# Kernel optimization log

Hardware: AMD Instinct MI355X
Metric: run time of the kernel (lower is better)

## Reference

```python
"""Hybrid conditioned autoregressive decoder trunk (DEPTH layers + final RMSNorm).
Each layer:
  token-mixing sub-layer: adaLN-modulated RMSNorm -> ONE combined input projection whose columns
    are partitioned into [MoBA q | k | v | gMLP u | gMLP v | branch gate A | branch gate B];
    branch A = MoBA block-sparse causal attention (NoPE), branch B = chunked causal gMLP spatial gating;
    each branch projected to D_MODEL, merged by per-channel sigmoid gates, ONE output projection,
    adaLN gate, residual add.
  channel-mixing sub-layer: adaLN-modulated RMSNorm -> gated MLP with causal depthwise conv (width 3)
    between up-projection and activation, adaLN gate, residual add.
Inputs: x (BATCH, SEQ, D_MODEL) f32, c (BATCH, D_MODEL) f32, per-layer weights stacked on a leading DEPTH axis.
Output: (BATCH, SEQ, D_MODEL).
"""
import jax
import jax.numpy as jnp
from jax import lax

D_MODEL = 1024
BATCH = 8
SEQ = 2048
DEPTH = 4

N_ATTN_HEADS = 8
HEAD_DIM = 64
ATTN_WIDTH = N_ATTN_HEADS * HEAD_DIM
MOBA_BLOCK = 256
MOBA_TOPK = 3
MOBA_Q_BLOCK = 64
N_SGU_GROUPS = 8
SGU_GROUP_DIM = 64
SGU_WIDTH = N_SGU_GROUPS * SGU_GROUP_DIM
SGU_CHUNK = 128
D_FF = 2816
CONV_WIDTH = 3
N_MOD = 6
EPS = 1e-6
IN_WIDTH = 3 * ATTN_WIDTH + 2 * SGU_WIDTH + 2 * D_MODEL


def rms_norm(x, g):
    xf = x.astype(jnp.float32)
    y = xf * lax.rsqrt(jnp.mean(xf * xf, axis=-1, keepdims=True) + EPS)
    return (y * g.astype(jnp.float32)).astype(x.dtype)


def modulate(h, shift, scale):
    return h * (1 + scale[:, None, :]) + shift[:, None, :]


def moba_attention(q, k, v):
    b, s, h, dh = q.shape
    s_pad = -(-s // MOBA_BLOCK) * MOBA_BLOCK
    pad = ((0, 0), (0, s_pad - s), (0, 0), (0, 0))
    nb = s_pad // MOBA_BLOCK
    q = jnp.pad(q * dh ** -0.5, pad).transpose(0, 2, 1, 3)
    kb = jnp.pad(k, pad).transpose(0, 2, 1, 3).reshape(b, h, nb, MOBA_BLOCK, dh)
    vb = jnp.pad(v, pad).transpose(0, 2, 1, 3).reshape(b, h, nb, MOBA_BLOCK, dh)
    topk = min(MOBA_TOPK, nb)
    k_mean = jnp.mean(kb.astype(jnp.float32), axis=3)
    route = jnp.einsum('bhsd,bhnd->bhsn', q.astype(jnp.float32), k_mean)
    q_block = jnp.arange(s_pad) // MOBA_BLOCK
    fully_past = jnp.arange(nb)[None, :] < q_block[:, None]
    route = jnp.where(fully_past, route, -jnp.inf)
    _, sel = lax.top_k(route, topk)
    nq = s_pad // MOBA_Q_BLOCK
    q_c = q.reshape(b, h, nq, MOBA_Q_BLOCK, dh).transpose(2, 0, 1, 3, 4)
    sel_c = sel.reshape(b, h, nq, MOBA_Q_BLOCK, topk).transpose(2, 0, 1, 3, 4)
    bi = jnp.arange(b)[:, None, None, None]
    hi = jnp.arange(h)[None, :, None, None]

    def query_block(args):
        ci, qc, selc = args
        pos_q = ci * MOBA_Q_BLOCK + jnp.arange(MOBA_Q_BLOCK)
        blk = (ci * MOBA_Q_BLOCK) // MOBA_BLOCK
        k_sel = kb[bi, hi, selc]
        v_sel = vb[bi, hi, selc]
        s_sel = jnp.einsum('bhqd,bhqnkd->bhqnk', qc, k_sel).astype(jnp.float32)
        valid = jnp.arange(topk)[None, :] < (pos_q // MOBA_BLOCK)[:, None]
        s_sel = jnp.where(valid[None, None, :, :, None], s_sel, -jnp.inf)
        k_own = lax.dynamic_index_in_dim(kb, blk, axis=2, keepdims=False)
        v_own = lax.dynamic_index_in_dim(vb, blk, axis=2, keepdims=False)
        s_own = jnp.einsum('bhqd,bhkd->bhqk', qc, k_own).astype(jnp.float32)
        pos_k = blk * MOBA_BLOCK + jnp.arange(MOBA_BLOCK)
        s_own = jnp.where(pos_k[None, :] <= pos_q[:, None], s_own, -jnp.inf)
        scores = jnp.concatenate(
            [s_sel.reshape(b, h, MOBA_Q_BLOCK, topk * MOBA_BLOCK), s_own], axis=-1)
        p = jax.nn.softmax(scores, axis=-1).astype(v.dtype)
        p_sel = p[..., :topk * MOBA_BLOCK].reshape(b, h, MOBA_Q_BLOCK, topk, MOBA_BLOCK)
        p_own = p[..., topk * MOBA_BLOCK:]
        return (jnp.einsum('bhqnk,bhqnkd->bhqd', p_sel, v_sel)
                + jnp.einsum('bhqk,bhkd->bhqd', p_own, v_own))

    out = lax.map(query_block, (jnp.arange(nq), q_c, sel_c))
    out = out.transpose(1, 0, 3, 2, 4).reshape(b, s_pad, h * dh)
    return out[:, :s]


def spatial_gating(u, v, g_v, w_s, b_s):
    b, s, _ = v.shape
    v = rms_norm(v, g_v).reshape(b, s // SGU_CHUNK, SGU_CHUNK, N_SGU_GROUPS, SGU_GROUP_DIM)
    causal = jnp.tril(jnp.ones((SGU_CHUNK, SGU_CHUNK), dtype=bool))
    w = jnp.where(causal[None], w_s, 0)
    mixed = jnp.einsum('gij,bnjgc->bnigc', w, v) + b_s.T[None, None, :, :, None]
    return u * mixed.reshape(b, s, SGU_WIDTH)


def causal_dwconv(h, w, bias):
    s = h.shape[1]
    hp = jnp.pad(h, ((0, 0), (CONV_WIDTH - 1, 0), (0, 0)))
    out = bias + w[CONV_WIDTH - 1] * h
    for i in range(CONV_WIDTH - 1):
        out = out + w[i] * hp[:, i:i + s]
    return out


def setup_inputs(seed: int = 0) -> dict:
    key = jax.random.key(seed)
    ks = jax.random.split(key, 18)

    def nrm(k, shape, scale):
        return jax.random.normal(k, shape, jnp.float32) * scale

    L = DEPTH
    return {
        'x': nrm(ks[0], (BATCH, SEQ, D_MODEL), 1.0),
        'c': nrm(ks[1], (BATCH, D_MODEL), 1.0),
        'w_mod': nrm(ks[2], (L, D_MODEL, N_MOD * D_MODEL), 0.5 * D_MODEL ** -0.5),
        'b_mod': nrm(ks[3], (L, N_MOD * D_MODEL), 0.02),
        'g_mix': 1.0 + nrm(ks[4], (L, D_MODEL), 0.05),
        'w_in': nrm(ks[5], (L, D_MODEL, IN_WIDTH), D_MODEL ** -0.5),
        'g_sgu': 1.0 + nrm(ks[6], (L, SGU_WIDTH), 0.05),
        'w_sgu_s': nrm(ks[7], (L, N_SGU_GROUPS, SGU_CHUNK, SGU_CHUNK), SGU_CHUNK ** -0.5),
        'b_sgu_s': 1.0 + nrm(ks[8], (L, N_SGU_GROUPS, SGU_CHUNK), 0.1),
        'w_attn_br': nrm(ks[9], (L, ATTN_WIDTH, D_MODEL), ATTN_WIDTH ** -0.5),
        'w_sgu_br': nrm(ks[10], (L, SGU_WIDTH, D_MODEL), SGU_WIDTH ** -0.5),
        'w_out': nrm(ks[11], (L, D_MODEL, D_MODEL), D_MODEL ** -0.5),
        'g_ffn': 1.0 + nrm(ks[12], (L, D_MODEL), 0.05),
        'w_up': nrm(ks[13], (L, D_MODEL, 2 * D_FF), D_MODEL ** -0.5),
        'w_conv': nrm(ks[14], (L, CONV_WIDTH, 2 * D_FF), CONV_WIDTH ** -0.5),
        'b_conv': nrm(ks[15], (L, 2 * D_FF), 0.02),
        'w_down': nrm(ks[16], (L, D_FF, D_MODEL), D_FF ** -0.5),
        'g_final': 1.0 + nrm(ks[17], (D_MODEL,), 0.05),
    }


def reference(x, c, w_mod, b_mod, g_mix, w_in, g_sgu, w_sgu_s, b_sgu_s, w_attn_br,
              w_sgu_br, w_out, g_ffn, w_up, w_conv, b_conv, w_down, g_final):
    b, s, _ = x.shape
    a3 = 3 * ATTN_WIDTH
    splits = [ATTN_WIDTH, 2 * ATTN_WIDTH, a3, a3 + SGU_WIDTH, a3 + 2 * SGU_WIDTH,
              a3 + 2 * SGU_WIDTH + D_MODEL]
    c_act = jax.nn.silu(c)
    for l in range(DEPTH):
        mod = c_act @ w_mod[l] + b_mod[l]
        shift_m, scale_m, gate_m, shift_f, scale_f, gate_f = jnp.split(mod, N_MOD, axis=-1)

        h = modulate(rms_norm(x, g_mix[l]), shift_m, scale_m)
        q, k, v, u, vs, gate_a, gate_s = jnp.split(h @ w_in[l], splits, axis=-1)
        head_shape = (b, s, N_ATTN_HEADS, HEAD_DIM)
        y_attn = moba_attention(q.reshape(head_shape), k.reshape(head_shape),
                                v.reshape(head_shape)) @ w_attn_br[l]
        y_sgu = spatial_gating(jax.nn.gelu(u), jax.nn.gelu(vs), g_sgu[l],
                               w_sgu_s[l], b_sgu_s[l]) @ w_sgu_br[l]
        merged = jax.nn.sigmoid(gate_a) * y_attn + jax.nn.sigmoid(gate_s) * y_sgu
        x = x + gate_m[:, None, :] * (merged @ w_out[l])

        h = modulate(rms_norm(x, g_ffn[l]), shift_f, scale_f)
        act, lin = jnp.split(causal_dwconv(h @ w_up[l], w_conv[l], b_conv[l]), 2, axis=-1)
        x = x + gate_f[:, None, :] * ((jax.nn.silu(act) * lin) @ w_down[l])
    return rms_norm(x, g_final)
```

## Files before the change

kernel.hip:

```cpp
#include <hip/hip_runtime.h>
#include <hip/hip_cooperative_groups.h>
#include <hip/hip_bf16.h>
#include <cstdio>
#include <cstdint>
#include <cmath>
namespace cg = cooperative_groups;
namespace pg8 {
#define PG8_LAS __attribute__((address_space(3)))
typedef unsigned short bf16_t;
typedef short bf16x8 __attribute__((ext_vector_type(8)));
typedef float f32x4 __attribute__((ext_vector_type(4)));
typedef unsigned u32x4 __attribute__((ext_vector_type(4)));
constexpr int BM = 256, BK = 64, HALF = 128, HTB = HALF * BK * 2  , STAGE_BYTES = 8 * HTB, NXCD = 8, WGM = 8;

__host__ __device__ __forceinline__ int lds_byte(int r, int c) { const int st = (r >> 4) * 2 + (c >> 5), rr = r & 15, cc = c & 31, ob = rr * 64 + cc * 2; return st * 1024 + (ob ^ (((ob >> 9) & 1) << 5)); }
__host__ __device__ __forceinline__ void stage_rc(int b, int& R, int& C) { const int st = b / 1024, sb = b % 1024, swz = sb ^ (((sb >> 9) & 1) << 5); R = (st >> 1) * 16 + swz / 64; C = (st & 1) * 32 + (swz % 64) / 2; }
__host__ __device__ __forceinline__ int perm32(int rho) { const int n = rho >> 4, i = rho & 15; return 8 * (i >> 2) + 4 * n + (i & 3); }

struct Unit { int pm, pn; };
struct Gemm { const bf16_t* A; const bf16_t* Bt; int M, N, K, lda; };

struct StaticOrder {
    int nM, nN, nwg, G, c;
    __host__ __device__ void init(int M, int N, int G_, int c_) { nM = M / BM; nN = N / BM; nwg = nM * nN; G = G_; c = c_; }
    __host__ __device__ bool next(int i, Unit& u) const {
        const long L = (long)i * G + c; if (L >= nwg) return false;
        int wgid = (int)L; { const int q = nwg / NXCD, r = nwg % NXCD, xcd = wgid % NXCD, off = wgid / NXCD; wgid = (xcd < r ? xcd * (q + 1) : r * (q + 1) + (xcd - r) * q) + off; }
        const int nig = WGM * nN, gid = wgid / nig, fm = gid * WGM, gsz = (nM - fm) < WGM ? (nM - fm) : WGM;
        u.pm = fm + ((wgid % nig) % gsz); u.pn = (wgid % nig) / gsz; return true;
    }
    __device__ __forceinline__ void a_ready(const Unit&) const {}
    __device__ __forceinline__ void done(const Unit&) const {}
};

__device__ __forceinline__ unsigned cvt_pk_bf16(float lo, float hi) { unsigned r; asm volatile("v_cvt_pk_bf16_f32 %0, %1, %2" : "=v"(r) : "v"(lo), "v"(hi)); return r; }
typedef float f32x2 __attribute__((ext_vector_type(2)));
__device__ __forceinline__ float fast_sigmoid(float x) { return __builtin_amdgcn_rcpf(1.0f + __builtin_amdgcn_exp2f(-1.4426950408889634f * x)); }
__device__ __forceinline__ float gelu_tanh(float x) { const float z2 = 1.5957691216057308f * (x + 0.044715f * x * x * x); return x * fast_sigmoid(z2); }
__device__ __forceinline__ float bf_lo(unsigned w) { return __uint_as_float(w << 16); }
__device__ __forceinline__ float bf_hi(unsigned w) { return __uint_as_float(w & 0xffff0000u); }
constexpr float QSCALE = 0.125f * 1.4426950408889634f;

struct EpiIn {
    static constexpr bool PERM = true, AFTER_DRAIN = false;
    bf16_t* P; float* kms;
    __device__ __forceinline__ void operator()(const f32x4 (&acc)[2][2][4][2], const Unit& u, int wr, int wc, int fr, int fq) const {
        const int pn = u.pn;
        const int row0 = u.pm * BM + wr * 64 + fr, col0 = pn * BM + wc * 32 + 8 * fq;
        f32x4 ks[2][2];
#pragma unroll
        for (int a = 0; a < 2; ++a)
#pragma unroll
            for (int b = 0; b < 2; ++b) ks[a][b] = (f32x4){0.f, 0.f, 0.f, 0.f};
#pragma unroll
        for (int ai = 0; ai < 2; ++ai)
#pragma unroll
            for (int m = 0; m < 4; ++m) { bf16_t* rowp = P + (size_t)(row0 + ai * HALF + m * 16) * 4608 + col0;
#pragma unroll
                for (int bj = 0; bj < 2; ++bj) { f32x4 v0 = acc[ai][bj][m][0], v1 = acc[ai][bj][m][1];
                    if (pn < 2) { v0 = v0 * QSCALE; v1 = v1 * QSCALE; }
                    else if (pn < 4) { ks[bj][0] += v0; ks[bj][1] += v1; }
                    else if (pn < 6) { }
                    else if (pn < 10) {
#pragma unroll
                        for (int i = 0; i < 4; ++i) { v0[i] = gelu_tanh(v0[i]); v1[i] = gelu_tanh(v1[i]); } }
                    else {
#pragma unroll
                        for (int i = 0; i < 4; ++i) { v0[i] = fast_sigmoid(v0[i]); v1[i] = fast_sigmoid(v1[i]); } }
                    u32x4 w; w.x = cvt_pk_bf16(v0[0], v0[1]); w.y = cvt_pk_bf16(v0[2], v0[3]); w.z = cvt_pk_bf16(v1[0], v1[1]); w.w = cvt_pk_bf16(v1[2], v1[3]);
                    *(u32x4*)(rowp + bj * HALF) = w; } }
        if (pn >= 2 && pn < 4) {
            const int b = u.pm >> 3, blk = u.pm & 7;
#pragma unroll
            for (int bj = 0; bj < 2; ++bj)
#pragma unroll
                for (int n = 0; n < 2; ++n)
#pragma unroll
                    for (int i = 0; i < 4; ++i) { float s = ks[bj][n][i];
                        s += __shfl_xor(s, 1); s += __shfl_xor(s, 2); s += __shfl_xor(s, 4); s += __shfl_xor(s, 8);
                        if (fr == 0) { const int kc = (pn - 2) * 256 + bj * 128 + wc * 32 + 8 * fq + 4 * n + i; const int h = kc >> 6, d = kc & 63;
                            kms[(size_t)wr * 32768 + ((size_t)((b * 8 + h) * 8 + blk)) * 64 + d] = s; } }
        }
    }
};

struct EpiBranch {
    static constexpr bool PERM = true, AFTER_DRAIN = false;
    const bf16_t* Gt; bf16_t* Mg; int accum;
    __device__ __forceinline__ void operator()(const f32x4 (&acc)[2][2][4][2], const Unit& u, int wr, int wc, int fr, int fq) const {
        const int row0 = u.pm * BM + wr * 64 + fr, col0 = u.pn * BM + wc * 32 + 8 * fq;
#pragma unroll
        for (int ai = 0; ai < 2; ++ai)
#pragma unroll
            for (int m = 0; m < 4; ++m) { const size_t row = (size_t)(row0 + ai * HALF + m * 16);
#pragma unroll
                for (int bj = 0; bj < 2; ++bj) { const int col = col0 + bj * HALF;
                    const u32x4 g = *(const u32x4*)(Gt + row * 4608 + col);
                    const f32x4 a0 = acc[ai][bj][m][0], a1 = acc[ai][bj][m][1];
                    float o0 = bf_lo(g.x) * a0[0], o1 = bf_hi(g.x) * a0[1], o2 = bf_lo(g.y) * a0[2], o3 = bf_hi(g.y) * a0[3];
                    float o4 = bf_lo(g.z) * a1[0], o5 = bf_hi(g.z) * a1[1], o6 = bf_lo(g.w) * a1[2], o7 = bf_hi(g.w) * a1[3];
                    bf16_t* mp = Mg + row * 1024 + col;
                    if (accum) { const u32x4 p = *(const u32x4*)mp;
                        o0 += bf_lo(p.x); o1 += bf_hi(p.x); o2 += bf_lo(p.y); o3 += bf_hi(p.y); o4 += bf_lo(p.z); o5 += bf_hi(p.z); o6 += bf_lo(p.w); o7 += bf_hi(p.w); }
                    u32x4 w; w.x = cvt_pk_bf16(o0, o1); w.y = cvt_pk_bf16(o2, o3); w.z = cvt_pk_bf16(o4, o5); w.w = cvt_pk_bf16(o6, o7);
                    *(u32x4*)mp = w; } }
    }
};

struct EpiRes {
    static constexpr bool PERM = false, AFTER_DRAIN = false;
    const float* base; float* out; const float* gate;
    __device__ __forceinline__ void operator()(const f32x4 (&acc)[2][2][4][2], const Unit& u, int wr, int wc, int fr, int fq) const {
        const float* gp = gate + (size_t)(u.pm >> 3) * 6144;
        const int col0 = u.pn * BM + wc * 32 + 4 * fq;
#pragma unroll
        for (int bj = 0; bj < 2; ++bj)
#pragma unroll
            for (int n = 0; n < 2; ++n) { const int c = col0 + bj * HALF + n * 16; const f32x4 g4 = *(const f32x4*)(gp + c);
#pragma unroll
                for (int ai = 0; ai < 2; ++ai)
#pragma unroll
                    for (int m = 0; m < 4; ++m) { const size_t off = (size_t)(u.pm * BM + ai * HALF + wr * 64 + m * 16 + fr) * 1024 + c;
                        const f32x4 bs = *(const f32x4*)(base + off); *(f32x4*)(out + off) = bs + g4 * acc[ai][bj][m][n]; } }
    }
};

struct EpiPlain {
    static constexpr bool PERM = true, AFTER_DRAIN = false;
    bf16_t* O; int ldc;
    __device__ __forceinline__ void operator()(const f32x4 (&acc)[2][2][4][2], const Unit& u, int wr, int wc, int fr, int fq) const {
        const int row0 = u.pm * BM + wr * 64 + fr, col0 = u.pn * BM + wc * 32 + 8 * fq;
#pragma unroll
        for (int ai = 0; ai < 2; ++ai)
#pragma unroll
            for (int m = 0; m < 4; ++m) { bf16_t* rowp = O + (size_t)(row0 + ai * HALF + m * 16) * ldc + col0;
#pragma unroll
                for (int bj = 0; bj < 2; ++bj) { const f32x4 v0 = acc[ai][bj][m][0], v1 = acc[ai][bj][m][1];
                    u32x4 w; w.x = cvt_pk_bf16(v0[0], v0[1]); w.y = cvt_pk_bf16(v0[2], v0[3]); w.z = cvt_pk_bf16(v1[0], v1[1]); w.w = cvt_pk_bf16(v1[2], v1[3]);
                    *(u32x4*)(rowp + bj * HALF) = w; } }
    }
};
template <class Epi, class Sched, bool ALIGN_EPI = false, bool SP2 = false>
__device__ __forceinline__ void gemm_phase(PG8_LAS unsigned char* lds, const Gemm g, const Sched& S, const Epi& E) {
    int tid_l = threadIdx.x; asm volatile("" : "+v"(tid_l)); const int tid = tid_l, wid = __builtin_amdgcn_readfirstlane(tid >> 6), lane = tid & 63, wr = wid >> 2, wc = wid & 3, fr = lane & 15, fq = lane >> 4;
    const int K = g.K, nt = K / BK, lda = g.lda;
    unsigned voffA[2], voffB[2];
#pragma unroll
    for (int i = 0; i < 2; ++i) { int R, C; stage_rc(tid * 16 + i * 8192, R, C); const int Rb = Epi::PERM ? ((R & ~31) + perm32(R & 31)) : R;
        voffA[i] = (unsigned)(R * lda + C) * 2u; voffB[i] = (unsigned)(Rb * K + C) * 2u; }
    const size_t kstep = (size_t)(BK * 2);
    const size_t hstep = (size_t)HALF * K * 2;
    const size_t tstep = 2 * hstep; const size_t hstepA = (size_t)HALF * lda * 2, tstepA = 2 * hstepA;
    const unsigned ldsw = (unsigned)wid * 1024u;
    const int aoff = lds_byte(wr * 64 + fr, fq * 8), boff = lds_byte(wc * 32 + fr, fq * 8);
#define PG8_SA(b, h) (((b) * 2 + (h)) * HTB)
#define PG8_SB(b, h) ((4 + (b) * 2 + (h)) * HTB)
#define PG8_STAGE(bufoff, gbase, voff) do { _Pragma("unroll") for (int _i = 0; _i < 2; ++_i) \
        __builtin_amdgcn_global_load_lds((const unsigned*)((const char*)(gbase) + (voff)[_i]), (PG8_LAS unsigned*)(lds + (bufoff) + ldsw + _i * 8192), 16, 0, 0); } while (0)
#define PG8_LDA(dst, b, h) do { _Pragma("unroll") for (int m = 0; m < 4; ++m) _Pragma("unroll") for (int k = 0; k < 2; ++k) dst[m][k] = *(const PG8_LAS bf16x8*)(lds + PG8_SA(b, h) + aoff + m * 2048 + k * 1024); } while (0)
#define PG8_LDB(dst, b, h) do { _Pragma("unroll") for (int n = 0; n < 2; ++n) _Pragma("unroll") for (int k = 0; k < 2; ++k) dst[n][k] = *(const PG8_LAS bf16x8*)(lds + PG8_SB(b, h) + boff + n * 2048 + k * 1024); } while (0)
#define PG8_MMA(ai, bj, At, Bt) do { __builtin_amdgcn_s_setprio(1); _Pragma("unroll") for (int m = 0; m < 4; ++m) _Pragma("unroll") for (int n = 0; n < 2; ++n) _Pragma("unroll") for (int k = 0; k < 2; ++k) \
        acc[ai][bj][m][n] = __builtin_amdgcn_mfma_f32_16x16x32_bf16(Bt[n][k], At[m][k], acc[ai][bj][m][n], 0, 0, 0); __builtin_amdgcn_s_setprio(0); } while (0)
#define PG8_WAIT_V(n) asm volatile("s_waitcnt vmcnt(" #n ")" ::: "memory")
#define PG8_WAIT_L(n) asm volatile("s_waitcnt lgkmcnt(" #n ")" ::: "memory")
#define PG8_BAR __builtin_amdgcn_s_barrier()
#define PG8_SCHED __builtin_amdgcn_sched_barrier(0)
    Unit cur, nxt; int ui = 0;
    if (!S.next(0, cur)) return;
    f32x4 acc[2][2][4][2];
#pragma unroll
    for (int a = 0; a < 2; ++a)
#pragma unroll
        for (int b = 0; b < 2; ++b)
#pragma unroll
            for (int m = 0; m < 4; ++m)
#pragma unroll
                for (int n = 0; n < 2; ++n) acc[a][b][m][n] = (f32x4){0.f, 0.f, 0.f, 0.f};
    bf16x8 At[4][2], B0[2][2], B1[2][2];
    const char* cA = (const char*)g.A + (size_t)cur.pm * tstepA; const char* cB = (const char*)g.Bt + (size_t)cur.pn * tstep;
    S.a_ready(cur);
    if constexpr (SP2) {
        PG8_STAGE(PG8_SB(0, 0), cB, voffB); PG8_STAGE(PG8_SB(0, 1), cB + hstep, voffB); PG8_STAGE(PG8_SA(0, 0), cA, voffA); PG8_STAGE(PG8_SA(0, 1), cA + hstepA, voffA);
        if (wr == 1) PG8_BAR;
        PG8_WAIT_V(2); PG8_BAR;
        PG8_STAGE(PG8_SB(1, 0), cB + kstep, voffB); PG8_STAGE(PG8_SA(1, 0), cA + kstep, voffA); PG8_STAGE(PG8_SB(1, 1), cB + hstep + kstep, voffB);
        PG8_WAIT_V(6); PG8_BAR;
    } else {
        PG8_STAGE(PG8_SB(0, 0), cB, voffB); PG8_STAGE(PG8_SA(0, 0), cA, voffA); PG8_STAGE(PG8_SB(0, 1), cB + hstep, voffB); PG8_STAGE(PG8_SA(0, 1), cA + hstepA, voffA);
        if (wr == 1) PG8_BAR;
        PG8_WAIT_V(4); PG8_BAR;
        PG8_STAGE(PG8_SB(1, 0), cB + kstep, voffB); PG8_STAGE(PG8_SA(1, 0), cA + kstep, voffA); PG8_STAGE(PG8_SB(1, 1), cB + hstep + kstep, voffB);
        PG8_WAIT_V(6); PG8_BAR;
    }
    for (;;) {
        const bool has_next = S.next(ui + 1, nxt);
        const char* nA = has_next ? (const char*)g.A + (size_t)nxt.pm * tstepA : cA; const char* nB = has_next ? (const char*)g.Bt + (size_t)nxt.pn * tstep : cB;
        for (int t = 0; t < nt; t += 2) {
            const bool last = (t == nt - 2);
            const char* a1 = cA + (size_t)(t + 1) * kstep;
            const char* a2 = last ? nA : cA + (size_t)(t + 2) * kstep; const char* b2 = last ? nB : cB + (size_t)(t + 2) * kstep;
            const char* a3 = a2 + kstep; const char* b3 = b2 + kstep;
            if (last && has_next) S.a_ready(nxt);
            if constexpr (SP2) {
            PG8_LDB(B0, 0, 0); PG8_LDB(B1, 0, 1); PG8_SCHED; PG8_LDA(At, 0, 0); PG8_STAGE(PG8_SA(1, 1), a1 + hstepA, voffA);
            PG8_WAIT_V(8); PG8_WAIT_L(0); PG8_BAR; PG8_MMA(0, 0, At, B0); PG8_MMA(0, 1, At, B1); PG8_BAR; PG8_SCHED;
            PG8_LDA(At, 0, 1); PG8_STAGE(PG8_SB(0, 0), b2, voffB); PG8_STAGE(PG8_SB(0, 1), b2 + hstep, voffB); PG8_STAGE(PG8_SA(0, 0), a2, voffA);
            PG8_WAIT_V(8); PG8_WAIT_L(0); PG8_BAR; PG8_MMA(1, 0, At, B0); PG8_MMA(1, 1, At, B1); PG8_BAR; PG8_SCHED;
            PG8_LDB(B0, 1, 0); PG8_LDB(B1, 1, 1); PG8_SCHED; PG8_LDA(At, 1, 0); PG8_STAGE(PG8_SA(0, 1), a2 + hstepA, voffA);
            PG8_WAIT_V(8); PG8_WAIT_L(0); PG8_BAR; PG8_MMA(0, 0, At, B0); PG8_MMA(0, 1, At, B1); PG8_BAR; PG8_SCHED;
            PG8_LDA(At, 1, 1); PG8_STAGE(PG8_SB(1, 0), b3, voffB); PG8_STAGE(PG8_SB(1, 1), b3 + hstep, voffB); PG8_STAGE(PG8_SA(1, 0), a3, voffA);
            PG8_WAIT_V(8); PG8_WAIT_L(0); PG8_BAR; PG8_MMA(1, 0, At, B0); PG8_MMA(1, 1, At, B1); PG8_BAR; PG8_SCHED;
            } else {
            PG8_LDB(B0, 0, 0); PG8_SCHED; PG8_LDA(At, 0, 0); PG8_STAGE(PG8_SA(1, 1), a1 + hstepA, voffA);
            PG8_WAIT_L(8); PG8_BAR; PG8_WAIT_L(0); PG8_MMA(0, 0, At, B0); PG8_BAR; PG8_SCHED;
            PG8_LDB(B1, 0, 1); PG8_STAGE(PG8_SB(0, 0), b2, voffB);
            PG8_BAR; PG8_WAIT_L(0); PG8_MMA(0, 1, At, B1); PG8_BAR;
            PG8_LDA(At, 0, 1); PG8_STAGE(PG8_SA(0, 0), a2, voffA);
            PG8_BAR; PG8_WAIT_L(0); PG8_MMA(1, 0, At, B0); PG8_BAR; PG8_SCHED;
            PG8_STAGE(PG8_SB(0, 1), b2 + hstep, voffB);
            PG8_WAIT_V(6); PG8_BAR; PG8_MMA(1, 1, At, B1); PG8_BAR;
            PG8_LDB(B0, 1, 0); PG8_SCHED; PG8_LDA(At, 1, 0); PG8_STAGE(PG8_SA(0, 1), a2 + hstepA, voffA);
            PG8_WAIT_L(8); PG8_BAR; PG8_WAIT_L(0); PG8_MMA(0, 0, At, B0); PG8_BAR; PG8_SCHED;
            PG8_LDB(B1, 1, 1); PG8_STAGE(PG8_SB(1, 0), b3, voffB);
            PG8_BAR; PG8_WAIT_L(0); PG8_MMA(0, 1, At, B1); PG8_BAR;
            PG8_LDA(At, 1, 1); PG8_STAGE(PG8_SA(1, 0), a3, voffA);
            PG8_BAR; PG8_WAIT_L(0); PG8_MMA(1, 0, At, B0); PG8_BAR; PG8_SCHED;
            PG8_STAGE(PG8_SB(1, 1), b3 + hstep, voffB);
            PG8_WAIT_V(6); PG8_BAR; PG8_MMA(1, 1, At, B1); PG8_BAR;
            }
        }
        if constexpr (ALIGN_EPI) { if (wr == 0) PG8_BAR; }
        if constexpr (!Epi::AFTER_DRAIN) { E(acc, cur, wr, wc, fr, fq); S.done(cur); }
        if (!has_next) break;
#pragma unroll
        for (int a = 0; a < 2; ++a)
#pragma unroll
            for (int b = 0; b < 2; ++b)
#pragma unroll
                for (int m = 0; m < 4; ++m)
#pragma unroll
                    for (int n = 0; n < 2; ++n) acc[a][b][m][n] = (f32x4){0.f, 0.f, 0.f, 0.f};
        cur = nxt; cA = nA; cB = nB; ++ui;
        if constexpr (ALIGN_EPI) { if (wr == 1) PG8_BAR; }
    }
    PG8_WAIT_V(0);
    if constexpr (!ALIGN_EPI) { if (wr == 0) PG8_BAR; }
    PG8_BAR;
    if constexpr (Epi::AFTER_DRAIN) { E.fused(acc, cur, wr, wc, fr, fq, lds, wid, lane); S.done(cur); }
#undef PG8_SA
#undef PG8_SB
#undef PG8_STAGE
#undef PG8_LDA
#undef PG8_LDB
#undef PG8_MMA
#undef PG8_WAIT_V
#undef PG8_WAIT_L
#undef PG8_BAR
#undef PG8_SCHED
}
}

namespace attn_body {
using bf16=__hip_bfloat16;
using bf16x8=__attribute__((ext_vector_type(8)))short;
using s16x4=__attribute__((ext_vector_type(4)))short;
using f32x16=__attribute__((ext_vector_type(16)))float;
using u32x4=__attribute__((ext_vector_type(4)))unsigned;
using f32x4v=__attribute__((ext_vector_type(4)))float;
__device__ __forceinline__ float bf2f(short v){return __uint_as_float(((unsigned)(unsigned short)v)<<16);}
constexpr int BATCH=8,NHEAD=8,SEQ=2048,D=64,DM=4608;
constexpr int NW=8,QBLK=32,QB=QBLK*NW,KVBLK=64,NQB=SEQ/QB;
constexpr int ATTN_PITCH=DM, ATTN_UNIT_ROWS=QB;
__device__ __forceinline__ int crow(int r,int hi){return (r&3)+8*(r>>2)+4*hi;}
#define SBAR() __builtin_amdgcn_sched_barrier(0)
__device__ __forceinline__ void cmask(f32x16&p0,f32x16&p1,int jb,int qrel,int hi){
  const float NEG=-INFINITY; int kb=64*jb+4*hi;
  #pragma unroll
  for(int r=0;r<16;++r){int kv=kb+(r&3)+8*(r>>2); if(kv>qrel)p0[r]=NEG; if(kv+32>qrel)p1[r]=NEG;}
}

constexpr int NSLOT=3, SLOTB=8192;
constexpr int LDS_K=0, LDS_V=NSLOT*SLOTB, LDS_WS=2*NSLOT*SLOTB, LDS_OST=LDS_WS+NW*64*4, LDS_BYTES=LDS_OST+NW*4096;
constexpr float C2=0.125f*1.4426950408889634f;
__device__ __forceinline__ void glds16(const void*gsrc,unsigned lds_dst){unsigned keep;
  asm volatile("s_mov_b32 %0, m0\n\ts_mov_b32 m0, %2\n\ts_nop 0\n\tglobal_load_lds_dwordx4 %1, off\n\ts_mov_b32 m0, %0":"=&s"(keep):"v"(gsrc),"s"(lds_dst):"memory");}
__device__ __forceinline__ float max3f(float a,float b,float c){float r;asm("v_max3_f32 %0, %1, %2, %3":"=v"(r):"v"(a),"v"(b),"v"(c));return r;}
__device__ __forceinline__ float max2f(float a,float b){float r;asm("v_max_f32_e32 %0, %1, %2":"=v"(r):"v"(a),"v"(b));return r;}
__device__ __forceinline__ float fadd_s(float a,float b){float r;asm("v_add_f32_e32 %0, %1, %2":"=v"(r):"v"(a),"v"(b));return r;}
__device__ __forceinline__ float fsub_s(float a,float b){float r;asm("v_sub_f32_e32 %0, %1, %2":"=v"(r):"v"(a),"v"(b));return r;}
typedef float f32x2_t __attribute__((ext_vector_type(2))); typedef __bf16 bf16x2_t __attribute__((ext_vector_type(2)));
__device__ __forceinline__ unsigned cvtpk_s(float lo,float hi){f32x2_t v={lo,hi};bf16x2_t b=__builtin_convertvector(v,bf16x2_t);return __builtin_bit_cast(unsigned,b);}
#define WAIT_BAR(N) asm volatile("s_waitcnt vmcnt(" #N ") lgkmcnt(0)\n\ts_barrier":::"memory")

__device__ __forceinline__ void qkt(f32x16&p0,f32x16&p1,const char*Kslot,const bf16x8*qr,const f32x16&negm,int r32,int hi){
  const char*kb=Kslot+hi*1024+r32*16;
  #pragma unroll
  for(int d0=0;d0<4;++d0){
    const bf16x8 b0=*reinterpret_cast<const bf16x8*>(kb+d0*2048);
    const bf16x8 b1=*reinterpret_cast<const bf16x8*>(kb+d0*2048+512);
    if(d0==0){p0=__builtin_amdgcn_mfma_f32_32x32x16_bf16(b0,qr[0],negm,0,0,0);p1=__builtin_amdgcn_mfma_f32_32x32x16_bf16(b1,qr[0],negm,0,0,0);}
    else{p0=__builtin_amdgcn_mfma_f32_32x32x16_bf16(b0,qr[d0],p0,0,0,0);p1=__builtin_amdgcn_mfma_f32_32x32x16_bf16(b1,qr[d0],p1,0,0,0);}}
}
typedef __attribute__((address_space(3))) const char* lds_cptr;
typedef short v4i16_t __attribute__((ext_vector_type(4)));
__device__ __forceinline__ void kload8(bf16x8*kf,lds_cptr kp){
  kf[0]=*(const __attribute__((address_space(3))) bf16x8*)(kp);      kf[1]=*(const __attribute__((address_space(3))) bf16x8*)(kp+512);
  kf[2]=*(const __attribute__((address_space(3))) bf16x8*)(kp+2048); kf[3]=*(const __attribute__((address_space(3))) bf16x8*)(kp+2560);
  kf[4]=*(const __attribute__((address_space(3))) bf16x8*)(kp+4096); kf[5]=*(const __attribute__((address_space(3))) bf16x8*)(kp+4608);
  kf[6]=*(const __attribute__((address_space(3))) bf16x8*)(kp+6144); kf[7]=*(const __attribute__((address_space(3))) bf16x8*)(kp+6656);
}
__device__ __forceinline__ void kload2(bf16x8*kf,lds_cptr kp,int j){ kf[2*j]=*(const __attribute__((address_space(3))) bf16x8*)(kp+j*2048); kf[2*j+1]=*(const __attribute__((address_space(3))) bf16x8*)(kp+j*2048+512); }
__device__ __forceinline__ s16x4 vtr(lds_cptr p){ return __builtin_bit_cast(s16x4,__builtin_amdgcn_ds_read_tr16_b64_v4i16((__attribute__((address_space(3))) v4i16_t*)p)); }
__device__ __forceinline__ float rowmax(const f32x16&p0,const f32x16&p1){
  float a=max3f(p0[0],p0[1],p1[0]),b=max3f(p0[2],p0[3],p1[1]);a=max3f(a,p1[2],p1[3]);
  #pragma unroll
  for(int r=4;r<16;r+=4){a=max3f(a,p0[r],p0[r+1]);b=max3f(b,p0[r+2],p0[r+3]);a=max3f(a,p1[r],p1[r+1]);b=max3f(b,p1[r+2],p1[r+3]);}
  const float m=max2f(a,b);
  auto rr=__builtin_amdgcn_permlane32_swap(__float_as_uint(m),__float_as_uint(m),false,false);
  return max2f(__uint_as_float(rr[0]),__uint_as_float(rr[1]));
}
__device__ __forceinline__ void pv(f32x16*o,int vb,bf16x8 pa0,bf16x8 pa1,bf16x8 pa2,bf16x8 pa3){
  #pragma unroll
  for(int d0=0;d0<2;++d0){s16x4 lo[4],hi[4];
    #pragma unroll
    for(int ks=0;ks<4;++ks){
      asm volatile("ds_read_b64_tr_b16 %0,%1 offset:%c2":"=&v"(lo[ks]):"v"(vb),"i"(d0*4096+ks*1024):"memory");
      asm volatile("ds_read_b64_tr_b16 %0,%1 offset:%c2":"=&v"(hi[ks]):"v"(vb),"i"(d0*4096+ks*1024+512):"memory");}
    asm volatile("s_waitcnt lgkmcnt(0)":::"memory");SBAR();
    #define PK(k) (bf16x8){lo[k][0],lo[k][1],lo[k][2],lo[k][3],hi[k][0],hi[k][1],hi[k][2],hi[k][3]}
    o[d0]=__builtin_amdgcn_mfma_f32_32x32x16_bf16(pa0,PK(0),o[d0],0,0,0);
    o[d0]=__builtin_amdgcn_mfma_f32_32x32x16_bf16(pa1,PK(1),o[d0],0,0,0);
    o[d0]=__builtin_amdgcn_mfma_f32_32x32x16_bf16(pa2,PK(2),o[d0],0,0,0);
    o[d0]=__builtin_amdgcn_mfma_f32_32x32x16_bf16(pa3,PK(3),o[d0],0,0,0);
    #undef PK
  }
}

#ifndef ATTN_STORE16
#define ATTN_STORE16(p,v) (*(u32x4*)(p)=(v))
#endif
template<int THRL> __device__ __forceinline__ void attn_unit(int b,int h,int qb,const bf16*Q,const bf16*__restrict__ K,const bf16*__restrict__ V,bf16*O,const float*km,char*shm){
  int tid_l=threadIdx.x; asm volatile("":"+v"(tid_l)); const int tid=tid_l,lane=tid&63,r32=lane&31,hi=lane>>5; const int wid=__builtin_amdgcn_readfirstlane(tid>>6);
  const long rowbase=(long)b*SEQ; const int q0=qb*QB;
  const bf16*Qw=Q+(rowbase+q0+wid*QBLK)*DM+h*D;
  const bf16*Kh=K+rowbase*DM+h*D,*Vh=V+rowbase*DM+h*D;
  const unsigned lds0=(unsigned)(uintptr_t)shm;
  float*wsf=(float*)(shm+LDS_WS)+wid*64;
  const bf16*ksrc=Kh+(long)lane*DM+wid*8;
  const bf16*vsrc=Vh+(long)(16*(wid&3)+(lane>>2))*DM+(wid>>2)*32+(lane&3)*8;
  const unsigned kdst=lds0+LDS_K+wid*1024, vdst=lds0+LDS_V+wid*1024;
  #define DMA_K(t,slot) glds16(ksrc+(long)(t)*KVBLK*DM,(unsigned)__builtin_amdgcn_readfirstlane(kdst+(slot)))
  #define DMA_V(t,slot) glds16(vsrc+(long)(t)*KVBLK*DM,(unsigned)__builtin_amdgcn_readfirstlane(vdst+(slot)))
  const int vb0=(int)(lds0+LDS_V)+((lane>>4)&1)*32+(lane&3)*8+(4*hi+((lane&15)>>2))*64;
  const char*Kbase=shm+LDS_K; bf16x8 kf[8];
  const lds_cptr shm3=(lds_cptr)shm; const lds_cptr kp0=shm3+LDS_K+hi*1024+r32*16; const lds_cptr vp0=shm3+LDS_V+((lane>>4)&1)*32+(lane&3)*8+(4*hi+((lane&15)>>2))*64;
  const int NT=(q0+QB)/KVBLK;
  DMA_K(0,0);DMA_V(0,0);DMA_K(1,SLOTB);
  bf16x8 qr[4];
  #pragma unroll
  for(int d0=0;d0<4;++d0)qr[d0]=*reinterpret_cast<const bf16x8*>(&Qw[(long)r32*DM+d0*16+hi*8]);

  unsigned sel=(1u<<qb)-1u;
  if(qb>3){
    float rt[7];
    #pragma unroll
    for(int j=0;j<7;++j){ float pr=-INFINITY;
      if(j<qb){ const float*kp=km+j*64+8*hi; float s=0.f;
        #pragma unroll
        for(int d0=0;d0<4;++d0){ const f32x4v ka=*(const f32x4v*)(kp+16*d0)+*(const f32x4v*)(kp+32768+16*d0), kb2=*(const f32x4v*)(kp+16*d0+4)+*(const f32x4v*)(kp+32768+16*d0+4);
          s+=bf2f(qr[d0][0])*ka[0]+bf2f(qr[d0][1])*ka[1]+bf2f(qr[d0][2])*ka[2]+bf2f(qr[d0][3])*ka[3]+bf2f(qr[d0][4])*kb2[0]+bf2f(qr[d0][5])*kb2[1]+bf2f(qr[d0][6])*kb2[2]+bf2f(qr[d0][7])*kb2[3]; }
        s+=__shfl_xor(s,32); pr=s; }
      rt[j]=pr; }
    sel=0u;
    #pragma unroll
    for(int j=0;j<7;++j){ int rank=0;
      #pragma unroll
      for(int i=0;i<7;++i){ if(i!=j) rank+=((rt[i]>rt[j])||((rt[i]==rt[j])&&(i<j)))?1:0; }
      if(j<qb&&rank<3) sel|=(1u<<j); }
  }
  const float NEGB=-16384.f;
  float mhat=0.f,l_reg=0.f;f32x16 o[2];o[0]=f32x16{};o[1]=f32x16{};f32x16 negm=f32x16{};asm volatile("":"+v"(negm));
  const int qrel=wid*QBLK+r32;
  #define CMASK(P0,P1,t) do{int jb_=(t)-(NT-4); if(jb_>=0)cmask(P0,P1,jb_,qrel,hi); else if(!((sel>>((t)>>2))&1u)){ _Pragma("unroll") for(int r_=0;r_<16;++r_){P0[r_]=NEGB;P1[r_]=NEGB;} } }while(0)
  bool resc=false;
  #define START(P0,P1) do{ const float rm=rowmax(P0,P1); resc=false; \
    { const float dl=rm; mhat=fadd_s(mhat,dl); \
      _Pragma("unroll") for(int r=0;r<16;++r){P0[r]=fsub_s(P0[r],dl);P1[r]=fsub_s(P1[r],dl);} \
      _Pragma("unroll") for(int r=0;r<16;++r)negm[r]=-mhat; asm volatile("":"+v"(negm)); } \
    _Pragma("unroll") for(int r=0;r<16;++r)P0[r]=__builtin_amdgcn_exp2f(P0[r]); }while(0)
  #define RESC() do{ if(resc){ asm volatile("s_waitcnt lgkmcnt(0)":::"memory"); \
      _Pragma("unroll") for(int d_=0;d_<2;++d_) _Pragma("unroll") for(int r=0;r<16;++r)o[d_][r]*=wsf[crow(r,hi)]; } }while(0)
  f32x16 pA0,pA1,pB0,pB1;
  int sl_prev=0,sl_cur=0,sl_next=SLOTB;
  #define ROT() do{sl_prev=sl_cur;sl_cur=sl_next;sl_next=(sl_next==(NSLOT-1)*SLOTB)?0:sl_next+SLOTB;}while(0)
  DMA_K(2,2*SLOTB);
  WAIT_BAR(3);
  qkt(pA0,pA1,Kbase,qr,negm,r32,hi);asm volatile("s_nop 15\n\ts_nop 7":"+v"(pA0),"+v"(pA1));CMASK(pA0,pA1,0);
  START(pA0,pA1);
  _Pragma("unroll") for(int r=0;r<16;++r)pA1[r]=__builtin_amdgcn_exp2f(pA1[r]);
  WAIT_BAR(0);
  DMA_K(3,0);DMA_V(1,SLOTB);
  ROT();
  kload8(kf,kp0+sl_cur);
  WAIT_BAR(2);
  s16x4 vlo[8],vhi[8]; u32x4 pw0,pw1,pw2,pw3;
  #define PKW(P,B) cvtpk_s(P[B],P[B+1])
  #define PAF(k) __builtin_bit_cast(bf16x8,pw##k)
  #define VFR(i) (bf16x8){vlo[i][0],vlo[i][1],vlo[i][2],vlo[i][3],vhi[i][0],vhi[i][1],vhi[i][2],vhi[i][3]}
  #define PIN(x) asm volatile("":"+v"(x))
  #define MX3(a,b,c) __builtin_fmaxf(__builtin_fmaxf((a),(b)),(c))
  #define GAPA(MF,A0,A1,A2,A3,W0,W1,PW) do{ MF; sacc+=A0; sacc+=A1; sacc+=A2; sacc+=A3; PIN(sacc); W0; W1; PIN(PW); SBAR(); }while(0)
  #define EX(v) __builtin_amdgcn_exp2f(v)
  #define GAPB(MF,X,B) do{ MF; X[B]=EX(X[B]); X[B+1]=EX(X[B+1]); X[B+2]=EX(X[B+2]); X[B+3]=EX(X[B+3]); PIN(X); SBAR(); }while(0)
  #define VRD(i) do{ vlo[i]=vtr(vp_+(((i)>>2)*4096+((i)&3)*1024)); vhi[i]=vtr(vp_+(((i)>>2)*4096+((i)&3)*1024+512)); }while(0)
  #define KRD(G,j) do{ if(G){ kload2(kf,kp0+sl_next,j); SBAR(); } }while(0)
  #define STEP(C0,C1,P0,P1,t,GK,GV,GL) do{ SBAR(); \
    const lds_cptr vp_=vp0+sl_prev; \
    VRD(0); SBAR(); float sacc=(P0[0]+P0[1]); \
    GAPA(C0=__builtin_amdgcn_mfma_f32_32x32x16_bf16(kf[0],qr[0],negm,0,0,0), P0[2],P0[3],P0[4],P0[5],     pw0[0]=PKW(P0,0), pw0[1]=PKW(P0,2), pw0); \
    VRD(4); SBAR(); GAPA(C1=__builtin_amdgcn_mfma_f32_32x32x16_bf16(kf[1],qr[0],negm,0,0,0), P0[6],P0[7],P0[8],P0[9],     pw0[2]=PKW(P0,4), pw0[3]=PKW(P0,6), pw0); \
    VRD(1); SBAR(); GAPA(C0=__builtin_amdgcn_mfma_f32_32x32x16_bf16(kf[2],qr[1],C0,0,0,0),   P0[10],P0[11],P0[12],P0[13], pw1[0]=PKW(P0,8), pw1[1]=PKW(P0,10), pw1); \
    VRD(5); SBAR(); GAPA(C1=__builtin_amdgcn_mfma_f32_32x32x16_bf16(kf[3],qr[1],C1,0,0,0),   P0[14],P0[15],P1[0],P1[1],   pw1[2]=PKW(P0,12),pw1[3]=PKW(P0,14), pw1); \
    VRD(2); SBAR(); GAPA(C0=__builtin_amdgcn_mfma_f32_32x32x16_bf16(kf[4],qr[2],C0,0,0,0),   P1[2],P1[3],P1[4],P1[5],     pw2[0]=PKW(P1,0), pw2[1]=PKW(P1,2), pw2); \
    VRD(6); SBAR(); GAPA(C1=__builtin_amdgcn_mfma_f32_32x32x16_bf16(kf[5],qr[2],C1,0,0,0),   P1[6],P1[7],P1[8],P1[9],     pw2[2]=PKW(P1,4), pw2[3]=PKW(P1,6), pw2); \
    VRD(3); SBAR(); GAPA(C0=__builtin_amdgcn_mfma_f32_32x32x16_bf16(kf[6],qr[3],C0,0,0,0),   P1[10],P1[11],P1[12],P1[13], pw3[0]=PKW(P1,8), pw3[1]=PKW(P1,10), pw3); \
    VRD(7); SBAR(); GAPA(C1=__builtin_amdgcn_mfma_f32_32x32x16_bf16(kf[7],qr[3],C1,0,0,0),   P1[14],P1[15],0.f,0.f,       pw3[2]=PKW(P1,12),pw3[3]=PKW(P1,14), pw3); \
    l_reg+=sacc; \
    if(GK){DMA_K((t)+3,sl_cur);} if(GV){DMA_V((t)+1,sl_next);} \
    CMASK(C0,C1,t); \
    { float a=MX3(C0[0],C0[1],C1[0]),b=MX3(C0[2],C0[3],C1[1]); a=MX3(a,C1[2],C1[3]); \
      _Pragma("unroll") for(int r=4;r<16;r+=4){a=MX3(a,C0[r],C0[r+1]);b=MX3(b,C0[r+2],C0[r+3]);a=MX3(a,C1[r],C1[r+1]);b=MX3(b,C1[r+2],C1[r+3]);} \
      float rm=__builtin_fmaxf(a,b); { auto rr=__builtin_amdgcn_permlane32_swap(__float_as_uint(rm),__float_as_uint(rm),false,false); rm=__builtin_fmaxf(__uint_as_float(rr[0]),__uint_as_float(rr[1])); } \
      resc=false; \
      if(__builtin_expect(__any(rm>(float)THRL),0)){ const float dl=__builtin_fmaxf(rm,0.f); mhat+=dl; \
        _Pragma("unroll") for(int r=0;r<16;++r){C0[r]-=dl;C1[r]-=dl;} \
        _Pragma("unroll") for(int r=0;r<16;++r)negm[r]=-mhat; asm volatile("":"+v"(negm)); \
        const float f=__builtin_amdgcn_exp2f(-dl); l_reg*=f; if(hi==0)wsf[r32]=f; resc=true; } } \
    SBAR(); \
    GAPB(o[0]=__builtin_amdgcn_mfma_f32_32x32x16_bf16(PAF(0),VFR(0),o[0],0,0,0), C0,0); \
    GAPB(o[1]=__builtin_amdgcn_mfma_f32_32x32x16_bf16(PAF(0),VFR(4),o[1],0,0,0), C0,4); \
    KRD(GL,0); GAPB(o[0]=__builtin_amdgcn_mfma_f32_32x32x16_bf16(PAF(1),VFR(1),o[0],0,0,0), C0,8); \
    KRD(GL,1); GAPB(o[1]=__builtin_amdgcn_mfma_f32_32x32x16_bf16(PAF(1),VFR(5),o[1],0,0,0), C0,12); \
    KRD(GL,2); GAPB(o[0]=__builtin_amdgcn_mfma_f32_32x32x16_bf16(PAF(2),VFR(2),o[0],0,0,0), C1,0); \
    KRD(GL,3); GAPB(o[1]=__builtin_amdgcn_mfma_f32_32x32x16_bf16(PAF(2),VFR(6),o[1],0,0,0), C1,4); \
    GAPB(o[0]=__builtin_amdgcn_mfma_f32_32x32x16_bf16(PAF(3),VFR(3),o[0],0,0,0), C1,8); \
    GAPB(o[1]=__builtin_amdgcn_mfma_f32_32x32x16_bf16(PAF(3),VFR(7),o[1],0,0,0), C1,12); \
    }while(0)
  int t=1;
  for(;t+5<NT;t+=2){
    STEP(pB0,pB1,pA0,pA1,t,true,true,true);     WAIT_BAR(2); RESC(); ROT();
    STEP(pA0,pA1,pB0,pB1,t+1,true,true,true);   WAIT_BAR(2); RESC(); ROT();
  }
  #define ENDW(tt) do{ if((tt)+3<NT){WAIT_BAR(2);} else if((tt)+2<NT){WAIT_BAR(1);} else {WAIT_BAR(0);} }while(0)
  for(;t+1<NT;t+=2){
    STEP(pB0,pB1,pA0,pA1,t,(t+3<NT),(t+1<NT),(t+1<NT));       ENDW(t);   RESC(); ROT();
    STEP(pA0,pA1,pB0,pB1,t+1,(t+4<NT),(t+2<NT),(t+2<NT));     ENDW(t+1); RESC(); ROT();
  }
  STEP(pB0,pB1,pA0,pA1,NT-1,false,false,false); RESC();
  { float sacc=pB0[0]+pB0[1]; _Pragma("unroll") for(int r=2;r<16;++r)sacc+=pB0[r]; _Pragma("unroll") for(int r=0;r<16;++r)sacc+=pB1[r]; l_reg+=sacc;
    pw0=(u32x4){PKW(pB0,0),PKW(pB0,2),PKW(pB0,4),PKW(pB0,6)};pw1=(u32x4){PKW(pB0,8),PKW(pB0,10),PKW(pB0,12),PKW(pB0,14)};pw2=(u32x4){PKW(pB1,0),PKW(pB1,2),PKW(pB1,4),PKW(pB1,6)};pw3=(u32x4){PKW(pB1,8),PKW(pB1,10),PKW(pB1,12),PKW(pB1,14)};
    SBAR(); pv(o,vb0+sl_cur,PAF(0),PAF(1),PAF(2),PAF(3)); }
  #undef PKW
  #undef PAF
  #undef VFR
  #undef PIN
  #undef MX3
  #undef GAPA
  #undef GAPB
  #undef EX
  #undef VRD
  #undef KRD
  #undef STEP
  #undef ENDW
  {auto rr=__builtin_amdgcn_permlane32_swap(__float_as_uint(l_reg),__float_as_uint(l_reg),false,false);l_reg=__uint_as_float(rr[0])+__uint_as_float(rr[1]);}
  if(hi==0)wsf[32+r32]=l_reg;asm volatile("s_waitcnt lgkmcnt(0)":::"memory");
  float rli[16];
  #pragma unroll
  for(int r=0;r<16;++r)rli[r]=__builtin_amdgcn_rcpf(wsf[32+crow(r,hi)]);
  bf16*Ow=O+(rowbase+q0+wid*QBLK)*DM+h*D;
  { bf16*stg=(bf16*)(shm+LDS_OST)+wid*2048;
    #pragma unroll
    for(int r=0;r<16;++r){const int orow=crow(r,hi);
      #pragma unroll
      for(int d0=0;d0<2;++d0)stg[orow*64+d0*32+r32]=__float2bfloat16(o[d0][r]*rli[r]);}
    asm volatile("s_waitcnt lgkmcnt(0)":::"memory");
    #pragma unroll
    for(int i=0;i<4;++i){const int row=i*8+(lane>>3),ch=lane&7; const u32x4 v=*(const u32x4*)(stg+row*64+ch*8); ATTN_STORE16(Ow+(long)row*DM+ch*8,v);} }
  asm volatile("s_waitcnt lgkmcnt(0)\n\ts_barrier":::"memory");
  #undef DMA_K
  #undef DMA_V
  #undef CMASK
  #undef START
  #undef RESC
  #undef ROT
}
constexpr int ATTN_LDS_BYTES=LDS_BYTES;
#undef SBAR
#undef WAIT_BAR
}

#define GAS __attribute__((address_space(1)))
#define LAS __attribute__((address_space(3)))
typedef unsigned short bf16;
typedef unsigned v4u __attribute__((ext_vector_type(4)));
typedef unsigned v2u __attribute__((ext_vector_type(2)));
typedef float f32x4 __attribute__((ext_vector_type(4)));
typedef short bf16x8 __attribute__((ext_vector_type(8)));
#define LDS_WAIT() asm volatile("s_waitcnt lgkmcnt(0)" ::: "memory")
__device__ __forceinline__ unsigned f2bf(float f) { unsigned u = __builtin_bit_cast(unsigned, f); return (u + 0x7fffu + ((u >> 16) & 1u)) >> 16; }
__device__ __forceinline__ unsigned pk2(float lo, float hi) { return f2bf(lo) | (f2bf(hi) << 16); }

#ifndef PROBE
#define PROBE 0
#endif
constexpr int NWAVES = 8;
constexpr int DMODEL = 1024, NBATCH = 8, SEQL = 2048, MROWS = NBATCH * SEQL, NLAYER = 4;
constexpr int INW = 4608, DFF = 2816, UPW = 2 * DFF, NMODW = 6 * DMODEL;
constexpr int COL_Q = 0, COL_K = 512, COL_V = 1024, COL_U = 1536, COL_VS = 2048, COL_GA = 2560, COL_GS = 3584;
constexpr float RMS_EPS = 1e-6f;

constexpr size_t MiB = 1u << 20;
constexpr size_t WS_MOD = 0, WS_BAR = 896 * 1024, WS_BAR_BYTES = 16384, WS_KMS = 1 * MiB;
constexpr size_t WS_WIN = 2 * MiB;
constexpr size_t WS_WA = 11 * MiB;
constexpr size_t WS_WS = 12 * MiB;
constexpr size_t WS_WO = 13 * MiB;
constexpr size_t WS_WUP = 15 * MiB;
constexpr size_t WS_WDN = 26 * MiB;
constexpr size_t WS_WSG = 31 * MiB + 512 * 1024;
constexpr size_t WS_R1 = 32 * MiB;
constexpr size_t WS_G = 208 * MiB;
constexpr size_t WS_H = WS_G, WS_MG = WS_G + 32 * MiB;
constexpr size_t WS_END = 296 * MiB;

constexpr int RING_BYTES = 131072;
constexpr int LDS_BYTES = 147456;
constexpr int LDS_MISC = RING_BYTES;

__device__ __forceinline__ float wave_sum(float v) {
#pragma unroll
    for (int o = 1; o < 64; o <<= 1) v += __shfl_xor(v, o);
    return v;
}

__device__ __forceinline__ void transpose_item(const float* W, int K, int N, bf16* WT, LAS float* scr, int item, int lane) {
    const int nblk = N / 32, kb = item / nblk, nb = item % nblk, k0 = 64 * kb, n0 = 32 * nb;
#pragma unroll 8
    for (int i = 0; i < 32; ++i) { const int kk = 2 * i + (lane >> 5); scr[kk * 33 + (lane & 31)] = W[(size_t)(k0 + kk) * N + n0 + (lane & 31)]; }
    LDS_WAIT(); asm volatile("" ::: "memory");
    const int c = lane & 7;
#pragma unroll
    for (int j = 0; j < 4; ++j) { const int n = (lane >> 3) + 8 * j; const LAS float* s = scr + (8 * c) * 33 + n;
        v4u o; o.x = pk2(s[0 * 33], s[1 * 33]); o.y = pk2(s[2 * 33], s[3 * 33]); o.z = pk2(s[4 * 33], s[5 * 33]); o.w = pk2(s[6 * 33], s[7 * 33]);
        *(v4u*)(WT + (size_t)(n0 + n) * K + k0 + 8 * c) = o; }
    LDS_WAIT(); asm volatile("" ::: "memory");
}

__device__ __forceinline__ void norm_mod_row(const float* xrow, const float* g, const float* sc, const float* sh, bf16* orow, int lane) {
    f32x4 v[4]; float s = 0.f;
#pragma unroll
    for (int j = 0; j < 4; ++j) { v[j] = *(const f32x4*)(xrow + 4 * lane + 256 * j); s += (v[j].x * v[j].x + v[j].y * v[j].y) + (v[j].z * v[j].z + v[j].w * v[j].w); }
    const float rstd = 1.0f / sqrtf(wave_sum(s) * (1.0f / DMODEL) + RMS_EPS);
#pragma unroll
    for (int j = 0; j < 4; ++j) { const int c = 4 * lane + 256 * j;
        const f32x4 g4 = *(const f32x4*)(g + c), s4 = *(const f32x4*)(sc + c), h4 = *(const f32x4*)(sh + c);
        const f32x4 y = (v[j] * rstd * g4) * (s4 + 1.0f) + h4;
        v2u o; o.x = pk2(y.x, y.y); o.y = pk2(y.z, y.w); *(v2u*)(orow + c) = o; }
}
__device__ __forceinline__ void norm_final_row(const float* xrow, const float* g, float* orow, int lane) {
    f32x4 v[4]; float s = 0.f;
#pragma unroll
    for (int j = 0; j < 4; ++j) { v[j] = *(const f32x4*)(xrow + 4 * lane + 256 * j); s += (v[j].x * v[j].x + v[j].y * v[j].y) + (v[j].z * v[j].z + v[j].w * v[j].w); }
    const float rstd = 1.0f / sqrtf(wave_sum(s) * (1.0f / DMODEL) + RMS_EPS);
#pragma unroll
    for (int j = 0; j < 4; ++j) { const int c = 4 * lane + 256 * j; const f32x4 g4 = *(const f32x4*)(g + c); *(f32x4*)(orow + c) = v[j] * rstd * g4; }
}

__device__ __forceinline__ void phase_mod(const float* c, const float* w_mod, float* modp, LAS float* cact, int tid, int lane, int gw, int NGW) {
    for (int i = tid; i < NBATCH * DMODEL; i += NWAVES * 64) { const float v = c[i]; cact[i] = v / (1.0f + __expf(-v)); }
    __syncthreads();
    for (int it = gw; it < 96 * 16; it += NGW) {
        const int cgp = it % 96, kc = it / 96, l = cgp / 24, n0 = (cgp % 24) * 256 + 4 * lane;
        const float* wp = w_mod + ((size_t)l * DMODEL + kc * 64) * NMODW + n0;
        f32x4 acc[8];
#pragma unroll
        for (int b = 0; b < 8; ++b) acc[b] = (f32x4){0.f, 0.f, 0.f, 0.f};
#pragma unroll 8
        for (int k = 0; k < 64; ++k) { const f32x4 w = *(const f32x4*)(wp + (size_t)k * NMODW);
#pragma unroll
            for (int b = 0; b < 8; ++b) acc[b] += w * cact[b * DMODEL + kc * 64 + k]; }
#pragma unroll
        for (int b = 0; b < 8; ++b) *(f32x4*)(modp + ((size_t)(kc * 32 + l * 8 + b)) * NMODW + n0) = acc[b];
    }
}

__device__ __forceinline__ void phase_mod_reduce(const float* modp, const float* b_mod, float* mod, int gtid, int NGT) {
    for (int i4 = gtid; i4 < NLAYER * 8 * NMODW / 4; i4 += NGT) { const int i = i4 * 4, lb = i / NMODW, n = i % NMODW, l = lb >> 3;
        f32x4 s = *(const f32x4*)(b_mod + (size_t)l * NMODW + n);
#pragma unroll
        for (int kc = 0; kc < 16; ++kc) s += *(const f32x4*)(modp + ((size_t)(kc * 32 + lb)) * NMODW + n);
        *(f32x4*)(mod + i) = s; }
}

__device__ __forceinline__ void sgu_unit(int unit, bf16* P, const float* g_sgu, const bf16* Wsm, const float* b_s, LAS unsigned char* lds, int tid, int lane, int wave) {
    const int ihalf = unit & 1, bc = unit >> 1;
    const size_t row0 = (size_t)bc * 128;
    const int jmax = ihalf ? 128 : 64;
    LAS float* rstd = (LAS float*)(lds + LDS_MISC);
    for (int tt = 0; tt < 16; ++tt) { const int tok = wave * 16 + tt;
        const v4u w = *(const v4u*)(P + (row0 + tok) * INW + COL_VS + 8 * lane);
        float s = 0.f;
#pragma unroll
        for (int i = 0; i < 4; ++i) { const float a = pg8::bf_lo(w[i]), b2 = pg8::bf_hi(w[i]); s += a * a + b2 * b2; }
        s = wave_sum(s);
        if (lane == 0) rstd[tok] = 1.0f / sqrtf(s * (1.0f / 512.0f) + RMS_EPS);
    }
    __syncthreads();
    const int g = wave;
    LAS unsigned char* vt = lds + g * 16384;
    { const int c0 = (lane & 7) * 8; float gs[8];
#pragma unroll
        for (int e = 0; e < 8; ++e) gs[e] = g_sgu[g * 64 + c0 + e];
        for (int it = 0; it < jmax / 8; ++it) { const int j = it * 8 + (lane >> 3);
            const v4u w = *(const v4u*)(P + (row0 + j) * INW + COL_VS + g * 64 + c0);
            const float r = rstd[j];
#pragma unroll
            for (int e = 0; e < 8; ++e) { const float x = (e & 1) ? pg8::bf_hi(w[e >> 1]) : pg8::bf_lo(w[e >> 1]); const int c = c0 + e;
                *(LAS unsigned short*)(vt + c * 256 + ((((j >> 3) ^ (c & 15)) << 4) | ((j & 7) * 2))) = (unsigned short)f2bf(x * r * gs[e]); }
        }
    }
    LDS_WAIT(); asm volatile("" ::: "memory");
    f32x4 acc[4][4];
#pragma unroll
    for (int a = 0; a < 4; ++a)
#pragma unroll
        for (int b = 0; b < 4; ++b) acc[a][b] = (f32x4){0.f, 0.f, 0.f, 0.f};
    const int l15 = lane & 15, kq = lane >> 4;
    const bf16* Wg = Wsm + (size_t)g * 128 * 128;
    for (int ks = 0; ks < jmax / 32; ++ks) {
        bf16x8 af[4];
#pragma unroll
        for (int ct = 0; ct < 4; ++ct) { const int c = ct * 16 + l15; af[ct] = *(const LAS bf16x8*)(vt + c * 256 + (((ks * 4 + kq) ^ (c & 15)) << 4)); }
#pragma unroll
        for (int it = 0; it < 4; ++it) { const int itg = ihalf * 4 + it;
            if (32 * ks <= 16 * itg + 15) {
                const bf16x8 bfr = *(const bf16x8*)(Wg + (size_t)(itg * 16 + l15) * 128 + ks * 32 + 8 * kq);
#pragma unroll
                for (int ct = 0; ct < 4; ++ct) acc[it][ct] = __builtin_amdgcn_mfma_f32_16x16x32_bf16(af[ct], bfr, acc[it][ct], 0, 0, 0);
            } }
    }
#pragma unroll
    for (int it = 0; it < 4; ++it) { const int i = (ihalf * 4 + it) * 16 + l15; const float bias = b_s[g * 128 + i];
#pragma unroll
        for (int ct = 0; ct < 4; ++ct) { bf16* up = P + (row0 + i) * INW + COL_U + g * 64 + ct * 16 + 4 * kq;
            const v2u uw = *(const v2u*)up; const f32x4 d = acc[it][ct];
            v2u o; o.x = pk2(pg8::bf_lo(uw.x) * (d[0] + bias), pg8::bf_hi(uw.x) * (d[1] + bias)); o.y = pk2(pg8::bf_lo(uw.y) * (d[2] + bias), pg8::bf_hi(uw.y) * (d[3] + bias));
            *(v2u*)up = o; } }
    __syncthreads();
}

__device__ __forceinline__ void phase_conv(const bf16* U, const float* w_conv, const float* b_conv, bf16* Gb, int gtid, int NGT) {
    for (int idx = gtid; idx < (MROWS / 16) * (DFF / 8); idx += NGT) {
        const int rc = idx / (DFF / 8), cc = idx % (DFF / 8), c0 = cc * 8, t0 = rc * 16;
        float w0[16], w1[16], w2[16], bb[16], p1[16], p2[16];
#pragma unroll
        for (int hsel = 0; hsel < 2; ++hsel)
#pragma unroll
            for (int q = 0; q < 2; ++q) { const int col = hsel * DFF + c0 + 4 * q;
                const f32x4 a = *(const f32x4*)(w_conv + col), b = *(const f32x4*)(w_conv + UPW + col), c = *(const f32x4*)(w_conv + 2 * UPW + col), d = *(const f32x4*)(b_conv + col);
#pragma unroll
                for (int i = 0; i < 4; ++i) { w0[hsel * 8 + q * 4 + i] = a[i]; w1[hsel * 8 + q * 4 + i] = b[i]; w2[hsel * 8 + q * 4 + i] = c[i]; bb[hsel * 8 + q * 4 + i] = d[i]; } }
        const bool first = (t0 & (SEQL - 1)) == 0;
#pragma unroll
        for (int hsel = 0; hsel < 2; ++hsel) {
            v4u a = (v4u){0u, 0u, 0u, 0u}, b = (v4u){0u, 0u, 0u, 0u};
            if (!first) { a = *(const v4u*)(U + (size_t)(t0 - 2) * UPW + hsel * DFF + c0); b = *(const v4u*)(U + (size_t)(t0 - 1) * UPW + hsel * DFF + c0); }
#pragma unroll
            for (int i = 0; i < 4; ++i) { p2[hsel * 8 + 2 * i] = pg8::bf_lo(a[i]); p2[hsel * 8 + 2 * i + 1] = pg8::bf_hi(a[i]); p1[hsel * 8 + 2 * i] = pg8::bf_lo(b[i]); p1[hsel * 8 + 2 * i + 1] = pg8::bf_hi(b[i]); }
        }
#pragma unroll 2
        for (int t = 0; t < 16; ++t) {
            const v4u ua = *(const v4u*)(U + (size_t)(t0 + t) * UPW + c0), ul = *(const v4u*)(U + (size_t)(t0 + t) * UPW + DFF + c0);
            float cur[16], o[8];
#pragma unroll
            for (int i = 0; i < 4; ++i) { cur[2 * i] = pg8::bf_lo(ua[i]); cur[2 * i + 1] = pg8::bf_hi(ua[i]); cur[8 + 2 * i] = pg8::bf_lo(ul[i]); cur[8 + 2 * i + 1] = pg8::bf_hi(ul[i]); }
#pragma unroll
            for (int i = 0; i < 8; ++i) {
                const float a = bb[i] + w2[i] * cur[i] + w1[i] * p1[i] + w0[i] * p2[i];
                const float li = bb[8 + i] + w2[8 + i] * cur[8 + i] + w1[8 + i] * p1[8 + i] + w0[8 + i] * p2[8 + i];
                o[i] = a * pg8::fast_sigmoid(a) * li; }
#pragma unroll
            for (int i = 0; i < 16; ++i) { p2[i] = p1[i]; p1[i] = cur[i]; }
            v4u w; w.x = pk2(o[0], o[1]); w.y = pk2(o[2], o[3]); w.z = pk2(o[4], o[5]); w.w = pk2(o[6], o[7]);
            *(v4u*)(Gb + (size_t)(t0 + t) * DFF + c0) = w;
        }
    }
}

#define RLX_AGENT __ATOMIC_RELAXED, __HIP_MEMORY_SCOPE_AGENT
#define XB_TMO      128
#define XB_XCNT(j)  (256  + 64 * (j))
#define XB_XSUB(j)  (1280 + 64 * (j))
#define XB_XGEN(j)  (2304 + 64 * (j))
#define XB_TOP      3328
#define XB_TOPGEN   3392
#define XCD_BAR_WORDS 3456
#define XB_SPIN_CAP (1u << 18)

__device__ __forceinline__ unsigned xb_ld(unsigned* p)              { return __hip_atomic_load(p, __ATOMIC_RELAXED, __HIP_MEMORY_SCOPE_AGENT); }
__device__ __forceinline__ unsigned xb_add(unsigned* p, unsigned v) { return __hip_atomic_fetch_add(p, v, __ATOMIC_RELAXED, __HIP_MEMORY_SCOPE_AGENT); }
__device__ __forceinline__ unsigned xb_xcc_id() { return (unsigned)__builtin_amdgcn_s_getreg((3 << 11) | 20) & 0xFu; }
#define XB_SPIN(cond, bar) do { unsigned _sp = 0; while (cond) { __builtin_amdgcn_s_sleep(1); \
    if ((++_sp & 255u) == 0u) { if (xb_ld(&(bar)[XB_TMO])) break; if (_sp > XB_SPIN_CAP) { atomicAdd(&(bar)[XB_TMO], 1u); break; } } } } while (0)

struct XcdBarrier {
    unsigned* bar; unsigned x;
    volatile LAS unsigned* st;
};

__device__ __forceinline__ XcdBarrier xcd_barrier_post(unsigned* bar, volatile LAS unsigned* st) {
    XcdBarrier b; b.bar = bar; b.x = xb_xcc_id(); b.st = st;
    if (threadIdx.x == 0) (void)xb_add(&bar[XB_XCNT(b.x)], 1u);
    return b;
}
__device__ __forceinline__ void xcd_barrier_complete(unsigned* bar, unsigned x, unsigned& nloc, unsigned& nx) {
    const unsigned G = gridDim.x * gridDim.y * gridDim.z;
    unsigned sum, cnt, mine, sp = 0u;
    for (;;) {
        sum = 0u; cnt = 0u; mine = 0u;
#pragma unroll
        for (unsigned j = 0; j < 16; ++j) { const unsigned c = xb_ld(&bar[XB_XCNT(j)]); sum += c; cnt += (c > 0u) ? 1u : 0u; mine = (j == x) ? c : mine; }
        if (sum == G) break;
        __builtin_amdgcn_s_sleep(1);
        if ((++sp & 255u) == 0u) { if (xb_ld(&bar[XB_TMO])) break; if (sp > XB_SPIN_CAP) { atomicAdd(&bar[XB_TMO], 1u); break; } }
    }
    nloc = mine > 0u ? mine : 1u; nx = cnt > 0u ? cnt : 1u;
}

__device__ __forceinline__ void xcd_barrier(const XcdBarrier& b) {
    asm volatile("s_waitcnt vmcnt(0)" ::: "memory");
    __syncthreads();
    if (threadIdx.x == 0) {
        unsigned* bar = b.bar;
        __builtin_amdgcn_s_waitcnt(0);
        unsigned nloc = b.st[0], nx = b.st[1];
        if (nloc == 0u) { xcd_barrier_complete(bar, b.x, nloc, nx); b.st[0] = nloc; b.st[1] = nx; }
        const unsigned old = xb_add(&bar[XB_XSUB(b.x)], 1u);
        const unsigned gen = old / nloc;
        if (old + 1u == (gen + 1u) * nloc) {
            __builtin_amdgcn_fence(__ATOMIC_RELEASE, "agent");
            asm volatile("s_waitcnt vmcnt(0)" ::: "memory");
            const unsigned og = xb_add(&bar[XB_TOP], 1u);
            const unsigned tg = og / nx;
            if (og + 1u == (tg + 1u) * nx) xb_add(&bar[XB_TOPGEN], 1u);
            else XB_SPIN(xb_ld(&bar[XB_TOPGEN]) == tg, bar);
            __builtin_amdgcn_fence(__ATOMIC_ACQUIRE, "agent");
            xb_add(&bar[XB_XGEN(b.x)], 1u);
            asm volatile("s_waitcnt vmcnt(0)" ::: "memory");
        } else {
            XB_SPIN(xb_ld(&bar[XB_XGEN(b.x)]) == gen, bar);
            __builtin_amdgcn_fence(__ATOMIC_ACQUIRE, "agent");
            asm volatile("s_waitcnt vmcnt(0)" ::: "memory");
        }
    }
    __syncthreads();
}

struct Args { const float* in[18]; float* out; unsigned char* ws; };
typedef __attribute__((address_space(4))) const char* kptr_t;
#define KA_INIT kptr_t ka_ = (kptr_t)__builtin_amdgcn_kernarg_segment_ptr(); asm volatile("" : "+s"(ka_));
#define ARG_IN(i) (*(const float* const __attribute__((address_space(4)))*)(ka_ + 8 * (i)))
#define ARG_OUT (*(float* const __attribute__((address_space(4)))*)(ka_ + 8 * 18))
#define ARG_WS (*(unsigned char* const __attribute__((address_space(4)))*)(ka_ + 8 * 19))
#define PHASE_IDS KA_INIT int tid = threadIdx.x; asm volatile("" : "+v"(tid)); const int lane = tid & 63, wave = __builtin_amdgcn_readfirstlane(tid >> 6), G = gridDim.x, NGW = G * NWAVES, gw = blockIdx.x * NWAVES + wave; \
    unsigned char* const ws = ARG_WS; (void)lane; (void)gw; (void)NGW; (void)ws;
#define GRID_SYNC() do { KA_INIT XcdBarrier xb_; xb_.bar = (unsigned*)(ARG_WS + WS_BAR); xb_.x = xb_xcc_id(); xb_.st = (volatile LAS unsigned*)((LAS unsigned char*)lds_raw + LDS_MISC + 1024); xcd_barrier(xb_); } while (0)

__global__ void __launch_bounds__(NWAVES * 64, 2) fwd_mega(Args args) {
    extern __shared__ __attribute__((aligned(16))) unsigned char lds_raw[];
    LAS unsigned char* lds = (LAS unsigned char*)lds_raw;
    if (args.ws == nullptr) { cg::grid_group grid = cg::this_grid(); grid.sync(); }
    {
        volatile LAS unsigned* xst = (volatile LAS unsigned*)(lds + LDS_MISC + 1024);
        if (threadIdx.x == 0) { xst[0] = 0u; xst[1] = 0u; }
        __syncthreads();
        (void)xcd_barrier_post((unsigned*)(args.ws + WS_BAR), xst);
    }
    { PHASE_IDS phase_mod(ARG_IN(1), ARG_IN(2), (float*)(ws + WS_R1), (LAS float*)lds, tid, lane, gw, NGW); }
    GRID_SYNC();
    { PHASE_IDS phase_mod_reduce((const float*)(ws + WS_R1), ARG_IN(3), (float*)(ws + WS_MOD), blockIdx.x * (NWAVES * 64) + tid, G * NWAVES * 64); }
    GRID_SYNC();

#pragma unroll 1
    for (int l = 0; l < NLAYER; ++l) {
        for (int rep_ = 0; rep_ < ((PROBE == 4) ? 2 : 1); ++rep_) {
            if (rep_) GRID_SYNC();
            PHASE_IDS
            LAS float* scr = (LAS float*)(lds + wave * 16384);
            const float* w_in = ARG_IN(5) + (size_t)l * DMODEL * INW; const float* w_a = ARG_IN(9) + (size_t)l * 512 * DMODEL; const float* w_s = ARG_IN(10) + (size_t)l * 512 * DMODEL;
            const float* w_o = ARG_IN(11) + (size_t)l * DMODEL * DMODEL; const float* w_up = ARG_IN(13) + (size_t)l * DMODEL * UPW; const float* w_dn = ARG_IN(16) + (size_t)l * DFF * DMODEL;
            constexpr int I_IN = (DMODEL / 64) * (INW / 32), I_A = (512 / 64) * (DMODEL / 32), I_O = (DMODEL / 64) * (DMODEL / 32), I_UP = (DMODEL / 64) * (UPW / 32), I_DN = (DFF / 64) * (DMODEL / 32);
            constexpr int NITEMS = I_IN + 2 * I_A + I_O + I_UP + I_DN;
            for (int it = gw; it < NITEMS; it += NGW) {
                int r = it;
                if (r < I_IN) { transpose_item(w_in, DMODEL, INW, (bf16*)(ws + WS_WIN), scr, r, lane); continue; } r -= I_IN;
                if (r < I_A) { transpose_item(w_a, 512, DMODEL, (bf16*)(ws + WS_WA), scr, r, lane); continue; } r -= I_A;
                if (r < I_A) { transpose_item(w_s, 512, DMODEL, (bf16*)(ws + WS_WS), scr, r, lane); continue; } r -= I_A;
                if (r < I_O) { transpose_item(w_o, DMODEL, DMODEL, (bf16*)(ws + WS_WO), scr, r, lane); continue; } r -= I_O;
                if (r < I_UP) { transpose_item(w_up, DMODEL, UPW, (bf16*)(ws + WS_WUP), scr, r, lane); continue; } r -= I_UP;
                transpose_item(w_dn, DFF, DMODEL, (bf16*)(ws + WS_WDN), scr, r, lane);
            }
            const float* wsg = ARG_IN(7) + (size_t)l * 8 * 128 * 128; bf16* Wsm = (bf16*)(ws + WS_WSG);
            for (int ch = blockIdx.x * (NWAVES * 64) + tid; ch < 8 * 128 * 16; ch += G * NWAVES * 64) {
                const int i = (ch >> 4) & 127, j0 = (ch & 15) * 8;
                const f32x4 a = *(const f32x4*)(wsg + (size_t)ch * 8), b = *(const f32x4*)(wsg + (size_t)ch * 8 + 4);
                float v[8] = {a[0], a[1], a[2], a[3], b[0], b[1], b[2], b[3]};
#pragma unroll
                for (int e = 0; e < 8; ++e) if (j0 + e > i) v[e] = 0.f;
                v4u o; o.x = pk2(v[0], v[1]); o.y = pk2(v[2], v[3]); o.z = pk2(v[4], v[5]); o.w = pk2(v[6], v[7]);
                *(v4u*)(Wsm + (size_t)ch * 8) = o;
            }
            const float* gmix = ARG_IN(4) + (size_t)l * DMODEL; const float* modl = (const float*)(ws + WS_MOD) + (size_t)l * 8 * NMODW;
            const float* Xin = (l == 0) ? ARG_IN(0) : ARG_OUT; bf16* H = (bf16*)(ws + WS_H);
            for (int m = gw; m < MROWS; m += NGW) { const float* mb = modl + (size_t)(m >> 11) * NMODW;
                norm_mod_row(Xin + (size_t)m * DMODEL, gmix, mb + DMODEL, mb, H + (size_t)m * DMODEL, lane); }
        }
        GRID_SYNC();
        for (int rep_ = 0; rep_ < ((PROBE == 1) ? 2 : 1); ++rep_) {
            if (rep_) GRID_SYNC();
            KA_INIT unsigned char* const ws = ARG_WS;
            pg8::Gemm g{(bf16*)(ws + WS_H), (bf16*)(ws + WS_WIN), MROWS, INW, DMODEL, DMODEL}; pg8::StaticOrder S; S.init(MROWS, INW, (int)gridDim.x, (int)blockIdx.x);
            pg8::EpiIn E{(bf16*)(ws + WS_R1), (float*)(ws + WS_KMS) + (size_t)l * 65536};
            pg8::gemm_phase<pg8::EpiIn, pg8::StaticOrder, true, true>(lds, g, S, E);
        }
        GRID_SYNC();
        {
            { KA_INIT unsigned char* const ws = ARG_WS; bf16* P = (bf16*)(ws + WS_R1); const float* kms = (const float*)(ws + WS_KMS) + (size_t)l * 65536;
              for (int i = blockIdx.x; i < 256; i += gridDim.x) {
                const int bh = i >> 2, s = i & 3;
#pragma unroll 1
                for (int k = 0; k < 2; ++k) { const int qb = k ? s : 7 - s;
                    attn_body::attn_unit<8>(bh >> 3, bh & 7, qb, (const attn_body::bf16*)(P + COL_Q), (const attn_body::bf16*)(P + COL_K), (const attn_body::bf16*)(P + COL_V), (attn_body::bf16*)(P + COL_Q),
                                            kms + (size_t)bh * 512, (char*)lds_raw); }
              } }
            __syncthreads();
            { PHASE_IDS
              const float* gsgu = ARG_IN(6) + (size_t)l * 512; const float* bs = ARG_IN(8) + (size_t)l * 8 * 128;
              for (int i = blockIdx.x; i < 256; i += G) sgu_unit(i, (bf16*)(ws + WS_R1), gsgu, (const bf16*)(ws + WS_WSG), bs, lds, tid, lane, wave); }
        }
        GRID_SYNC();
#pragma unroll 1
        for (int br_ = 0; br_ < ((PROBE == 2) ? 4 : 2); ++br_) { const int br = br_ & 1;
            { KA_INIT unsigned char* const ws = ARG_WS; bf16* P = (bf16*)(ws + WS_R1);
              pg8::Gemm g{br ? P + COL_U : P + COL_Q, br ? (bf16*)(ws + WS_WS) : (bf16*)(ws + WS_WA), MROWS, DMODEL, 512, INW}; pg8::StaticOrder S; S.init(MROWS, DMODEL, (int)gridDim.x, (int)blockIdx.x);
              pg8::EpiBranch E{br ? P + COL_GS : P + COL_GA, (bf16*)(ws + WS_MG), br};
              pg8::gemm_phase<pg8::EpiBranch, pg8::StaticOrder, true, true>(lds, g, S, E); }
            GRID_SYNC();
        }
        {
            KA_INIT unsigned char* const ws = ARG_WS; const float* modl = (const float*)(ws + WS_MOD) + (size_t)l * 8 * NMODW;
            pg8::Gemm g{(bf16*)(ws + WS_MG), (bf16*)(ws + WS_WO), MROWS, DMODEL, DMODEL, DMODEL}; pg8::StaticOrder S; S.init(MROWS, DMODEL, (int)gridDim.x, (int)blockIdx.x);
            pg8::EpiRes E{(l == 0) ? ARG_IN(0) : (const float*)ARG_OUT, ARG_OUT, modl + 2 * DMODEL};
            pg8::gemm_phase<pg8::EpiRes, pg8::StaticOrder, true, true>(lds, g, S, E);
        }
        GRID_SYNC();
        if (PROBE == 5) { for (int rep_ = 0; rep_ < 10; ++rep_) GRID_SYNC(); }
        for (int rep_ = 0; rep_ < ((PROBE == 6) ? 2 : 1); ++rep_) {
            if (rep_) GRID_SYNC();
            PHASE_IDS
            const float* gffn = ARG_IN(12) + (size_t)l * DMODEL; const float* modl = (const float*)(ws + WS_MOD) + (size_t)l * 8 * NMODW; const float* X = ARG_OUT; bf16* H = (bf16*)(ws + WS_H);
            for (int m = gw; m < MROWS; m += NGW) { const float* mb = modl + (size_t)(m >> 11) * NMODW;
                norm_mod_row(X + (size_t)m * DMODEL, gffn, mb + 4 * DMODEL, mb + 3 * DMODEL, H + (size_t)m * DMODEL, lane); }
        }
        GRID_SYNC();
        for (int rep_ = 0; rep_ < ((PROBE == 1) ? 2 : 1); ++rep_) {
            if (rep_) GRID_SYNC();
            KA_INIT unsigned char* const ws = ARG_WS;
            pg8::Gemm g{(bf16*)(ws + WS_H), (bf16*)(ws + WS_WUP), MROWS, UPW, DMODEL, DMODEL}; pg8::StaticOrder S; S.init(MROWS, UPW, (int)gridDim.x, (int)blockIdx.x);
            pg8::EpiPlain E{(bf16*)(ws + WS_R1), UPW};
            pg8::gemm_phase<pg8::EpiPlain, pg8::StaticOrder, true, true>(lds, g, S, E);
        }
        GRID_SYNC();
        for (int rep_ = 0; rep_ < ((PROBE == 3) ? 2 : 1); ++rep_) { if (rep_) GRID_SYNC(); PHASE_IDS
            phase_conv((const bf16*)(ws + WS_R1), ARG_IN(14) + (size_t)l * 3 * UPW, ARG_IN(15) + (size_t)l * UPW, (bf16*)(ws + WS_G), blockIdx.x * (NWAVES * 64) + tid, G * NWAVES * 64); }
        GRID_SYNC();
        {
            KA_INIT unsigned char* const ws = ARG_WS; const float* modl = (const float*)(ws + WS_MOD) + (size_t)l * 8 * NMODW;
            pg8::Gemm g{(bf16*)(ws + WS_G), (bf16*)(ws + WS_WDN), MROWS, DMODEL, DFF, DFF}; pg8::StaticOrder S; S.init(MROWS, DMODEL, (int)gridDim.x, (int)blockIdx.x);
            pg8::EpiRes E{ARG_OUT, ARG_OUT, modl + 5 * DMODEL};
            pg8::gemm_phase<pg8::EpiRes, pg8::StaticOrder, true, true>(lds, g, S, E);
        }
        GRID_SYNC();
    }
    { PHASE_IDS float* X = ARG_OUT; const float* gf = ARG_IN(17); for (int m = gw; m < MROWS; m += NGW) norm_final_row(X + (size_t)m * DMODEL, gf, X + (size_t)m * DMODEL, lane); }
}

extern "C" void kernel_launch(void* const* d_in, const int* in_sizes, int n_in, void* d_out, int out_size, void* d_ws, size_t ws_size, hipStream_t stream) {
    static int grid = 0;
    if (grid == 0) {
        if (n_in != 18 || in_sizes[0] != MROWS * DMODEL || out_size != MROWS * DMODEL || ws_size < WS_END) {
            fprintf(stderr, "kernel_launch: unexpected shapes (n_in %d, in0 %d, out %d, ws %zu); nothing launched\n", n_in, n_in > 0 ? in_sizes[0] : -1, out_size, ws_size); grid = -1; return; }
        int dev = 0, cus = 0, per_cu = 0;
        hipGetDevice(&dev); hipDeviceGetAttribute(&cus, hipDeviceAttributeMultiprocessorCount, dev);
        if (hipFuncSetAttribute((const void*)fwd_mega, hipFuncAttributeMaxDynamicSharedMemorySize, LDS_BYTES) != hipSuccess) { fprintf(stderr, "kernel_launch: hipFuncSetAttribute failed\n"); grid = -1; return; }
        if (hipOccupancyMaxActiveBlocksPerMultiprocessor(&per_cu, (const void*)fwd_mega, NWAVES * 64, LDS_BYTES) != hipSuccess || per_cu < 1) { fprintf(stderr, "kernel_launch: occupancy query gave %d\n", per_cu); per_cu = 1; }
        (void)hipGetLastError();
        grid = cus * per_cu;
        fprintf(stderr, "kernel_launch: grid %d (%d CUs x %d)\n", grid, cus, per_cu);
    }
    if (grid < 0) return;
    hipMemsetAsync((char*)d_ws + WS_BAR, 0, WS_BAR_BYTES, stream);
    Args a{};
    for (int i = 0; i < 18; ++i) a.in[i] = (const float*)d_in[i];
    a.out = (float*)d_out; a.ws = (unsigned char*)d_ws;
    void* kargs[] = {&a};
    hipError_t e = hipLaunchCooperativeKernel((const void*)fwd_mega, dim3(grid), dim3(NWAVES * 64), kargs, LDS_BYTES, stream);
    if (e != hipSuccess) fprintf(stderr, "kernel_launch: cooperative launch failed: %s (grid %d)\n", hipGetErrorString(e), grid);
}
```

Measured before the change: 3.465 ms.

## Fuse attention and gMLP branch projections into one carried-accumulator GEMM phase

The two branch output GEMMs are merged into a single phase. A new dual scheduler visits each output tile twice: first with the attention operands, then with the gMLP operands. Between the two passes the accumulator is scaled by the ratio of the two branch gates, and the final epilogue multiplies by the gMLP gate. This drops one grid-wide sync and the read-modify-write of the merged buffer. Attention and spatial-gating outputs now go to separate compact buffers with a 512-wide pitch instead of being written back in place, which grows the workspace and adds a gate division with a reciprocal. Probe-only repetition scaffolding is also added.

```diff
diff --git a/kernel.hip b/kernel.hip
--- a/kernel.hip
+++ b/kernel.hip
@@ -17,8 +17,8 @@
 __host__ __device__ __forceinline__ void stage_rc(int b, int& R, int& C) { const int st = b / 1024, sb = b % 1024, swz = sb ^ (((sb >> 9) & 1) << 5); R = (st >> 1) * 16 + swz / 64; C = (st & 1) * 32 + (swz % 64) / 2; }
 __host__ __device__ __forceinline__ int perm32(int rho) { const int n = rho >> 4, i = rho & 15; return 8 * (i >> 2) + 4 * n + (i & 3); }
 
-struct Unit { int pm, pn; };
-struct Gemm { const bf16_t* A; const bf16_t* Bt; int M, N, K, lda; };
+struct Unit { int pm, pn, br; };
+struct Gemm { const bf16_t* A; const bf16_t* Bt; int M, N, K, lda; const bf16_t* A2; const bf16_t* Bt2; };
 
 struct StaticOrder {
     int nM, nN, nwg, G, c;
@@ -27,12 +27,19 @@
         const long L = (long)i * G + c; if (L >= nwg) return false;
         int wgid = (int)L; { const int q = nwg / NXCD, r = nwg % NXCD, xcd = wgid % NXCD, off = wgid / NXCD; wgid = (xcd < r ? xcd * (q + 1) : r * (q + 1) + (xcd - r) * q) + off; }
         const int nig = WGM * nN, gid = wgid / nig, fm = gid * WGM, gsz = (nM - fm) < WGM ? (nM - fm) : WGM;
-        u.pm = fm + ((wgid % nig) % gsz); u.pn = (wgid % nig) / gsz; return true;
+        u.pm = fm + ((wgid % nig) % gsz); u.pn = (wgid % nig) / gsz; u.br = 0; return true;
     }
     __device__ __forceinline__ void a_ready(const Unit&) const {}
     __device__ __forceinline__ void done(const Unit&) const {}
 };
 
+struct DualOrder {
+    StaticOrder so;
+    __host__ __device__ void init(int M, int N, int G_, int c_) { so.init(M, N, G_, c_); }
+    __host__ __device__ bool next(int i, Unit& u) const { if (!so.next(i >> 1, u)) return false; u.br = i & 1; return true; }
+    __device__ __forceinline__ void a_ready(const Unit&) const {}
+    __device__ __forceinline__ void done(const Unit&) const {}
+};
 __device__ __forceinline__ unsigned cvt_pk_bf16(float lo, float hi) { unsigned r; asm volatile("v_cvt_pk_bf16_f32 %0, %1, %2" : "=v"(r) : "v"(lo), "v"(hi)); return r; }
 typedef float f32x2 __attribute__((ext_vector_type(2)));
 __device__ __forceinline__ float fast_sigmoid(float x) { return __builtin_amdgcn_rcpf(1.0f + __builtin_amdgcn_exp2f(-1.4426950408889634f * x)); }
@@ -42,7 +49,7 @@
 constexpr float QSCALE = 0.125f * 1.4426950408889634f;
 
 struct EpiIn {
-    static constexpr bool PERM = true, AFTER_DRAIN = false;
+    static constexpr bool PERM = true, AFTER_DRAIN = false, CARRY = false;
     bf16_t* P; float* kms;
     __device__ __forceinline__ void operator()(const f32x4 (&acc)[2][2][4][2], const Unit& u, int wr, int wc, int fr, int fq) const {
         const int pn = u.pn;
@@ -85,7 +92,7 @@
 };
 
 struct EpiBranch {
-    static constexpr bool PERM = true, AFTER_DRAIN = false;
+    static constexpr bool PERM = true, AFTER_DRAIN = false, CARRY = false;
     const bf16_t* Gt; bf16_t* Mg; int accum;
     __device__ __forceinline__ void operator()(const f32x4 (&acc)[2][2][4][2], const Unit& u, int wr, int wc, int fr, int fq) const {
         const int row0 = u.pm * BM + wr * 64 + fr, col0 = u.pn * BM + wc * 32 + 8 * fq;
@@ -108,7 +115,7 @@
 };
 
 struct EpiRes {
-    static constexpr bool PERM = false, AFTER_DRAIN = false;
+    static constexpr bool PERM = false, AFTER_DRAIN = false, CARRY = false;
     const float* base; float* out; const float* gate;
     __device__ __forceinline__ void operator()(const f32x4 (&acc)[2][2][4][2], const Unit& u, int wr, int wc, int fr, int fq) const {
         const float* gp = gate + (size_t)(u.pm >> 3) * 6144;
@@ -126,7 +133,7 @@
 };
 
 struct EpiPlain {
-    static constexpr bool PERM = true, AFTER_DRAIN = false;
+    static constexpr bool PERM = true, AFTER_DRAIN = false, CARRY = false;
     bf16_t* O; int ldc;
     __device__ __forceinline__ void operator()(const f32x4 (&acc)[2][2][4][2], const Unit& u, int wr, int wc, int fr, int fq) const {
         const int row0 = u.pm * BM + wr * 64 + fr, col0 = u.pn * BM + wc * 32 + 8 * fq;
@@ -138,6 +145,37 @@
                 for (int bj = 0; bj < 2; ++bj) { const f32x4 v0 = acc[ai][bj][m][0], v1 = acc[ai][bj][m][1];
                     u32x4 w; w.x = cvt_pk_bf16(v0[0], v0[1]); w.y = cvt_pk_bf16(v0[2], v0[3]); w.z = cvt_pk_bf16(v1[0], v1[1]); w.w = cvt_pk_bf16(v1[2], v1[3]);
                     *(u32x4*)(rowp + bj * HALF) = w; } }
+    }
+};
+
+struct EpiBranch2 {
+    static constexpr bool PERM = true, AFTER_DRAIN = false, CARRY = true;
+    const bf16_t* P; bf16_t* Mg;
+    __device__ __forceinline__ void mid(f32x4 (&acc)[2][2][4][2], const Unit& u, int wr, int wc, int fr, int fq) const {
+        const int row0 = u.pm * BM + wr * 64 + fr, col0 = u.pn * BM + wc * 32 + 8 * fq;
+#pragma unroll
+        for (int ai = 0; ai < 2; ++ai)
+#pragma unroll
+            for (int m = 0; m < 4; ++m) { const bf16_t* rp = P + (size_t)(row0 + ai * HALF + m * 16) * 4608 + col0;
+#pragma unroll
+                for (int bj = 0; bj < 2; ++bj) { const u32x4 ga = *(const u32x4*)(rp + 2560 + bj * HALF), gs = *(const u32x4*)(rp + 3584 + bj * HALF);
+#pragma unroll
+                    for (int i = 0; i < 4; ++i) { const float r0 = bf_lo(ga[i]) * __builtin_amdgcn_rcpf(fmaxf(bf_lo(gs[i]), 1e-30f)), r1 = bf_hi(ga[i]) * __builtin_amdgcn_rcpf(fmaxf(bf_hi(gs[i]), 1e-30f));
+                        acc[ai][bj][m][i >> 1][(i & 1) * 2] *= r0; acc[ai][bj][m][i >> 1][(i & 1) * 2 + 1] *= r1; } } }
+    }
+    __device__ __forceinline__ void operator()(const f32x4 (&acc)[2][2][4][2], const Unit& u, int wr, int wc, int fr, int fq) const {
+        const int row0 = u.pm * BM + wr * 64 + fr, col0 = u.pn * BM + wc * 32 + 8 * fq;
+#pragma unroll
+        for (int ai = 0; ai < 2; ++ai)
+#pragma unroll
+            for (int m = 0; m < 4; ++m) { const size_t row = (size_t)(row0 + ai * HALF + m * 16);
+#pragma unroll
+                for (int bj = 0; bj < 2; ++bj) { const int col = col0 + bj * HALF;
+                    const u32x4 g = *(const u32x4*)(P + row * 4608 + 3584 + col);
+                    const f32x4 a0 = acc[ai][bj][m][0], a1 = acc[ai][bj][m][1];
+                    u32x4 w; w.x = cvt_pk_bf16(bf_lo(g.x) * a0[0], bf_hi(g.x) * a0[1]); w.y = cvt_pk_bf16(bf_lo(g.y) * a0[2], bf_hi(g.y) * a0[3]);
+                    w.z = cvt_pk_bf16(bf_lo(g.z) * a1[0], bf_hi(g.z) * a1[1]); w.w = cvt_pk_bf16(bf_lo(g.w) * a1[2], bf_hi(g.w) * a1[3]);
+                    *(u32x4*)(Mg + row * 1024 + col) = w; } }
     }
 };
 template <class Epi, class Sched, bool ALIGN_EPI = false, bool SP2 = false>
@@ -165,6 +203,8 @@
 #define PG8_WAIT_L(n) asm volatile("s_waitcnt lgkmcnt(" #n ")" ::: "memory")
 #define PG8_BAR __builtin_amdgcn_s_barrier()
 #define PG8_SCHED __builtin_amdgcn_sched_barrier(0)
+#define PG8_APTR(u) ((const char*)((u).br ? g.A2 : g.A) + (size_t)(u).pm * tstepA)
+#define PG8_BPTR(u) ((const char*)((u).br ? g.Bt2 : g.Bt) + (size_t)(u).pn * tstep)
     Unit cur, nxt; int ui = 0;
     if (!S.next(0, cur)) return;
     f32x4 acc[2][2][4][2];
@@ -177,7 +217,7 @@
 #pragma unroll
                 for (int n = 0; n < 2; ++n) acc[a][b][m][n] = (f32x4){0.f, 0.f, 0.f, 0.f};
     bf16x8 At[4][2], B0[2][2], B1[2][2];
-    const char* cA = (const char*)g.A + (size_t)cur.pm * tstepA; const char* cB = (const char*)g.Bt + (size_t)cur.pn * tstep;
+    const char* cA = PG8_APTR(cur); const char* cB = PG8_BPTR(cur);
     S.a_ready(cur);
     if constexpr (SP2) {
         PG8_STAGE(PG8_SB(0, 0), cB, voffB); PG8_STAGE(PG8_SB(0, 1), cB + hstep, voffB); PG8_STAGE(PG8_SA(0, 0), cA, voffA); PG8_STAGE(PG8_SA(0, 1), cA + hstepA, voffA);
@@ -194,7 +234,7 @@
     }
     for (;;) {
         const bool has_next = S.next(ui + 1, nxt);
-        const char* nA = has_next ? (const char*)g.A + (size_t)nxt.pm * tstepA : cA; const char* nB = has_next ? (const char*)g.Bt + (size_t)nxt.pn * tstep : cB;
+        const char* nA = has_next ? PG8_APTR(nxt) : cA; const char* nB = has_next ? PG8_BPTR(nxt) : cB;
         for (int t = 0; t < nt; t += 2) {
             const bool last = (t == nt - 2);
             const char* a1 = cA + (size_t)(t + 1) * kstep;
@@ -230,8 +270,9 @@
             }
         }
         if constexpr (ALIGN_EPI) { if (wr == 0) PG8_BAR; }
-        if constexpr (!Epi::AFTER_DRAIN) { E(acc, cur, wr, wc, fr, fq); S.done(cur); }
+        if constexpr (!Epi::AFTER_DRAIN) { if constexpr (Epi::CARRY) { if (cur.br == 0) E.mid(acc, cur, wr, wc, fr, fq); else E(acc, cur, wr, wc, fr, fq); } else E(acc, cur, wr, wc, fr, fq); S.done(cur); }
         if (!has_next) break;
+        if (!(Epi::CARRY && cur.br == 0))
 #pragma unroll
         for (int a = 0; a < 2; ++a)
 #pragma unroll
@@ -270,7 +311,7 @@
 __device__ __forceinline__ float bf2f(short v){return __uint_as_float(((unsigned)(unsigned short)v)<<16);}
 constexpr int BATCH=8,NHEAD=8,SEQ=2048,D=64,DM=4608;
 constexpr int NW=8,QBLK=32,QB=QBLK*NW,KVBLK=64,NQB=SEQ/QB;
-constexpr int ATTN_PITCH=DM, ATTN_UNIT_ROWS=QB;
+constexpr int ATTN_PITCH=DM, ATTN_UNIT_ROWS=QB, OPITCH=512;
 __device__ __forceinline__ int crow(int r,int hi){return (r&3)+8*(r>>2)+4*hi;}
 #define SBAR() __builtin_amdgcn_sched_barrier(0)
 __device__ __forceinline__ void cmask(f32x16&p0,f32x16&p1,int jb,int qrel,int hi){
@@ -477,7 +518,7 @@
   float rli[16];
   #pragma unroll
   for(int r=0;r<16;++r)rli[r]=__builtin_amdgcn_rcpf(wsf[32+crow(r,hi)]);
-  bf16*Ow=O+(rowbase+q0+wid*QBLK)*DM+h*D;
+  bf16*Ow=O+(rowbase+q0+wid*QBLK)*OPITCH+h*D;
   { bf16*stg=(bf16*)(shm+LDS_OST)+wid*2048;
     #pragma unroll
     for(int r=0;r<16;++r){const int orow=crow(r,hi);
@@ -485,7 +526,7 @@
       for(int d0=0;d0<2;++d0)stg[orow*64+d0*32+r32]=__float2bfloat16(o[d0][r]*rli[r]);}
     asm volatile("s_waitcnt lgkmcnt(0)":::"memory");
     #pragma unroll
-    for(int i=0;i<4;++i){const int row=i*8+(lane>>3),ch=lane&7; const u32x4 v=*(const u32x4*)(stg+row*64+ch*8); ATTN_STORE16(Ow+(long)row*DM+ch*8,v);} }
+    for(int i=0;i<4;++i){const int row=i*8+(lane>>3),ch=lane&7; const u32x4 v=*(const u32x4*)(stg+row*64+ch*8); ATTN_STORE16(Ow+(long)row*OPITCH+ch*8,v);} }
   asm volatile("s_waitcnt lgkmcnt(0)\n\ts_barrier":::"memory");
   #undef DMA_K
   #undef DMA_V
@@ -531,7 +572,9 @@
 constexpr size_t WS_R1 = 32 * MiB;
 constexpr size_t WS_G = 208 * MiB;
 constexpr size_t WS_H = WS_G, WS_MG = WS_G + 32 * MiB;
-constexpr size_t WS_END = 296 * MiB;
+constexpr size_t WS_SGO = WS_G + 64 * MiB;
+constexpr size_t WS_ATT = 296 * MiB;
+constexpr size_t WS_END = 312 * MiB;
 
 constexpr int RING_BYTES = 131072;
 constexpr int LDS_BYTES = 147456;
@@ -602,7 +645,7 @@
         *(f32x4*)(mod + i) = s; }
 }
 
-__device__ __forceinline__ void sgu_unit(int unit, bf16* P, const float* g_sgu, const bf16* Wsm, const float* b_s, LAS unsigned char* lds, int tid, int lane, int wave) {
+__device__ __forceinline__ void sgu_unit(int unit, const bf16* P, bf16* SO, const float* g_sgu, const bf16* Wsm, const float* b_s, LAS unsigned char* lds, int tid, int lane, int wave) {
     const int ihalf = unit & 1, bc = unit >> 1;
     const size_t row0 = (size_t)bc * 128;
     const int jmax = ihalf ? 128 : 64;
@@ -652,10 +695,10 @@
 #pragma unroll
     for (int it = 0; it < 4; ++it) { const int i = (ihalf * 4 + it) * 16 + l15; const float bias = b_s[g * 128 + i];
 #pragma unroll
-        for (int ct = 0; ct < 4; ++ct) { bf16* up = P + (row0 + i) * INW + COL_U + g * 64 + ct * 16 + 4 * kq;
+        for (int ct = 0; ct < 4; ++ct) { const bf16* up = P + (row0 + i) * INW + COL_U + g * 64 + ct * 16 + 4 * kq;
             const v2u uw = *(const v2u*)up; const f32x4 d = acc[it][ct];
             v2u o; o.x = pk2(pg8::bf_lo(uw.x) * (d[0] + bias), pg8::bf_hi(uw.x) * (d[1] + bias)); o.y = pk2(pg8::bf_lo(uw.y) * (d[2] + bias), pg8::bf_hi(uw.y) * (d[3] + bias));
-            *(v2u*)up = o; } }
+            *(v2u*)(SO + (row0 + i) * 512 + g * 64 + ct * 16 + 4 * kq) = o; } }
     __syncthreads();
 }
 
@@ -786,7 +829,7 @@
         __syncthreads();
         (void)xcd_barrier_post((unsigned*)(args.ws + WS_BAR), xst);
     }
-    { PHASE_IDS phase_mod(ARG_IN(1), ARG_IN(2), (float*)(ws + WS_R1), (LAS float*)lds, tid, lane, gw, NGW); }
+    for (int rep_ = 0; rep_ < ((PROBE == 11) ? 5 : 1); ++rep_) { if (rep_) GRID_SYNC(); PHASE_IDS phase_mod(ARG_IN(1), ARG_IN(2), (float*)(ws + WS_R1), (LAS float*)lds, tid, lane, gw, NGW); }
     GRID_SYNC();
     { PHASE_IDS phase_mod_reduce((const float*)(ws + WS_R1), ARG_IN(3), (float*)(ws + WS_MOD), blockIdx.x * (NWAVES * 64) + tid, G * NWAVES * 64); }
     GRID_SYNC();
@@ -836,31 +879,34 @@
         GRID_SYNC();
         {
             { KA_INIT unsigned char* const ws = ARG_WS; bf16* P = (bf16*)(ws + WS_R1); const float* kms = (const float*)(ws + WS_KMS) + (size_t)l * 65536;
+              for (int rep_ = 0; rep_ < ((PROBE == 7) ? 2 : 1); ++rep_)
               for (int i = blockIdx.x; i < 256; i += gridDim.x) {
                 const int bh = i >> 2, s = i & 3;
 #pragma unroll 1
                 for (int k = 0; k < 2; ++k) { const int qb = k ? s : 7 - s;
-                    attn_body::attn_unit<8>(bh >> 3, bh & 7, qb, (const attn_body::bf16*)(P + COL_Q), (const attn_body::bf16*)(P + COL_K), (const attn_body::bf16*)(P + COL_V), (attn_body::bf16*)(P + COL_Q),
+                    attn_body::attn_unit<8>(bh >> 3, bh & 7, qb, (const attn_body::bf16*)(P + COL_Q), (const attn_body::bf16*)(P + COL_K), (const attn_body::bf16*)(P + COL_V), (attn_body::bf16*)(ws + WS_ATT),
                                             kms + (size_t)bh * 512, (char*)lds_raw); }
               } }
             __syncthreads();
             { PHASE_IDS
               const float* gsgu = ARG_IN(6) + (size_t)l * 512; const float* bs = ARG_IN(8) + (size_t)l * 8 * 128;
-              for (int i = blockIdx.x; i < 256; i += G) sgu_unit(i, (bf16*)(ws + WS_R1), gsgu, (const bf16*)(ws + WS_WSG), bs, lds, tid, lane, wave); }
+              for (int rep_ = 0; rep_ < ((PROBE == 8) ? 2 : 1); ++rep_)
+              for (int i = blockIdx.x; i < 256; i += G) sgu_unit(i, (const bf16*)(ws + WS_R1), (bf16*)(ws + WS_SGO), gsgu, (const bf16*)(ws + WS_WSG), bs, lds, tid, lane, wave); }
         }
         GRID_SYNC();
-#pragma unroll 1
-        for (int br_ = 0; br_ < ((PROBE == 2) ? 4 : 2); ++br_) { const int br = br_ & 1;
-            { KA_INIT unsigned char* const ws = ARG_WS; bf16* P = (bf16*)(ws + WS_R1);
-              pg8::Gemm g{br ? P + COL_U : P + COL_Q, br ? (bf16*)(ws + WS_WS) : (bf16*)(ws + WS_WA), MROWS, DMODEL, 512, INW}; pg8::StaticOrder S; S.init(MROWS, DMODEL, (int)gridDim.x, (int)blockIdx.x);
-              pg8::EpiBranch E{br ? P + COL_GS : P + COL_GA, (bf16*)(ws + WS_MG), br};
-              pg8::gemm_phase<pg8::EpiBranch, pg8::StaticOrder, true, true>(lds, g, S, E); }
-            GRID_SYNC();
-        }
-        {
+        for (int rep_ = 0; rep_ < ((PROBE == 2) ? 2 : 1); ++rep_) {
+            if (rep_) GRID_SYNC();
+            KA_INIT unsigned char* const ws = ARG_WS;
+            pg8::Gemm g{(bf16*)(ws + WS_ATT), (bf16*)(ws + WS_WA), MROWS, DMODEL, 512, 512, (bf16*)(ws + WS_SGO), (bf16*)(ws + WS_WS)}; pg8::DualOrder S; S.init(MROWS, DMODEL, (int)gridDim.x, (int)blockIdx.x);
+            pg8::EpiBranch2 E{(bf16*)(ws + WS_R1), (bf16*)(ws + WS_MG)};
+            pg8::gemm_phase<pg8::EpiBranch2, pg8::DualOrder, true, true>(lds, g, S, E);
+        }
+        GRID_SYNC();
+        for (int rep_ = 0; rep_ < ((PROBE == 9) ? 2 : 1); ++rep_) {
+            if (rep_) GRID_SYNC();
             KA_INIT unsigned char* const ws = ARG_WS; const float* modl = (const float*)(ws + WS_MOD) + (size_t)l * 8 * NMODW;
             pg8::Gemm g{(bf16*)(ws + WS_MG), (bf16*)(ws + WS_WO), MROWS, DMODEL, DMODEL, DMODEL}; pg8::StaticOrder S; S.init(MROWS, DMODEL, (int)gridDim.x, (int)blockIdx.x);
-            pg8::EpiRes E{(l == 0) ? ARG_IN(0) : (const float*)ARG_OUT, ARG_OUT, modl + 2 * DMODEL};
+            pg8::EpiRes E{(l == 0) ? ARG_IN(0) : (const float*)ARG_OUT, (PROBE == 9 && rep_ == 0) ? (float*)(ws + 312 * MiB) : ARG_OUT, modl + 2 * DMODEL};
             pg8::gemm_phase<pg8::EpiRes, pg8::StaticOrder, true, true>(lds, g, S, E);
         }
         GRID_SYNC();
@@ -884,10 +930,11 @@
         for (int rep_ = 0; rep_ < ((PROBE == 3) ? 2 : 1); ++rep_) { if (rep_) GRID_SYNC(); PHASE_IDS
             phase_conv((const bf16*)(ws + WS_R1), ARG_IN(14) + (size_t)l * 3 * UPW, ARG_IN(15) + (size_t)l * UPW, (bf16*)(ws + WS_G), blockIdx.x * (NWAVES * 64) + tid, G * NWAVES * 64); }
         GRID_SYNC();
-        {
+        for (int rep_ = 0; rep_ < ((PROBE == 10) ? 2 : 1); ++rep_) {
+            if (rep_) GRID_SYNC();
             KA_INIT unsigned char* const ws = ARG_WS; const float* modl = (const float*)(ws + WS_MOD) + (size_t)l * 8 * NMODW;
             pg8::Gemm g{(bf16*)(ws + WS_G), (bf16*)(ws + WS_WDN), MROWS, DMODEL, DFF, DFF}; pg8::StaticOrder S; S.init(MROWS, DMODEL, (int)gridDim.x, (int)blockIdx.x);
-            pg8::EpiRes E{ARG_OUT, ARG_OUT, modl + 5 * DMODEL};
+            pg8::EpiRes E{ARG_OUT, (PROBE == 10 && rep_ == 0) ? (float*)(ws + 312 * MiB) : ARG_OUT, modl + 5 * DMODEL};
             pg8::gemm_phase<pg8::EpiRes, pg8::StaticOrder, true, true>(lds, g, S, E);
         }
         GRID_SYNC();
```

Result: faster. 3.397 ms (-2.0%).
